# Performance work log

Measured on AMD Instinct MI355X. Metric: run time of the kernel, lower is better.

Reference implementation:

```python
"""One inference step of a hybrid diffusion / flow-matching backbone (context as an un-noised prefix).

Trunk (DEPTH layers, shared weights for both request groups):
  even layer: x += gate * W_out[ silu(g_A) * BiRGLRU(conv4(x_A)) | silu(g_B) * BiRetention(q,k,v) ]
  odd layer : x += gate * W_out[ silu(g_C) * Re(FFT2_grouped(x_C)) | silu(g_D) * (B * conv3(C * x_D)) ]
  all branch inputs come from ONE combined input projection of adaLN-modulated RMSNorm(x);
  final RMSNorm. Latent tokens use (shift, scale, gate) from SiLU(c); context tokens from SiLU(c_ctx).

Inputs:
  x_prompt  (BATCH, SEQ, D_MODEL)           context tokens of new requests (group i)
  x_sample  (DEC_BATCH, DEC_SEQ, D_MODEL)   noisy latent tokens, flattened GRID_W-wide grid (group ii)
  state_lru (DEC_BATCH, N_EVEN, 2, BRANCH)  cached final context RG-LRU states (fwd, bwd) per even layer
  state_ret (DEC_BATCH, N_EVEN, 2, RET_HEADS, RET_HEAD_DIM, RET_HEAD_DIM)  cached final context retention states
  c (DEC_BATCH, D_MODEL) conditioning; c_ctx (D_MODEL,) learned context modulation vector; weights.
Returns the tuple (y_prompt, y_sample, new_state_lru, new_state_ret):
  y_prompt      (BATCH, SEQ, D_MODEL)
  y_sample      (DEC_BATCH, DEC_SEQ, D_MODEL)
  new_state_lru (BATCH, N_EVEN, 2, BRANCH)
  new_state_ret (BATCH, N_EVEN, 2, RET_HEADS, RET_HEAD_DIM, RET_HEAD_DIM)
"""
import jax, jax.numpy as jnp
from jax import lax


D_MODEL = 2048
BATCH = 32
SEQ = 256
DEPTH = 2
DEC_BATCH = 8
DEC_SEQ = 2048

GRID_W = 64
BRANCH = D_MODEL // 2
N_SLICES = 6
N_DIR = 2
N_EVEN = (DEPTH + 1) // 2
N_ODD = DEPTH // 2
LRU_HEADS = 8
LRU_HEAD_DIM = BRANCH // LRU_HEADS
LRU_CONV = 4
LRU_C = 8.0
RET_HEADS = 8
RET_HEAD_DIM = BRANCH // RET_HEADS
RET_CHUNK = 128
FOURIER_GROUPS = 4
SCONV = 3
ROPE_BASE = 10000.0
EPS = 1e-6


def rmsnorm(x, g):
    xf = x.astype(jnp.float32)
    y = xf * lax.rsqrt(jnp.mean(xf * xf, axis=-1, keepdims=True) + EPS)
    return (y * g.astype(jnp.float32)).astype(x.dtype)


def modulation(cond, ada_w, ada_b):
    m = jax.nn.silu(cond) @ ada_w + ada_b
    shift, scale, gate = jnp.split(m[:, None, :], 3, axis=-1)
    return shift, scale, gate


def dwconv(x, w, pad_lo, pad_hi):
    return lax.conv_general_dilated(
        x, w.astype(x.dtype)[:, None, :], window_strides=(1,), padding=[(pad_lo, pad_hi)],
        dimension_numbers=('NWC', 'WIO', 'NWC'), feature_group_count=x.shape[-1])


def grid_rope(n_tokens):
    rows = n_tokens // GRID_W
    row = jnp.repeat(jnp.arange(rows, dtype=jnp.float32), GRID_W)
    col = jnp.tile(jnp.arange(GRID_W, dtype=jnp.float32), rows)
    n_freq = RET_HEAD_DIM // 4
    freqs = ROPE_BASE ** (-jnp.arange(n_freq, dtype=jnp.float32) / n_freq)
    ang = jnp.concatenate([row[:, None] * freqs, col[:, None] * freqs], axis=-1)
    return jnp.cos(ang), jnp.sin(ang)


def apply_rope(x, cos, sin):
    x1, x2 = jnp.split(x, 2, axis=-1)
    cs, sn = cos[:, None, :], sin[:, None, :]
    return jnp.concatenate([x1 * cs - x2 * sn, x1 * sn + x2 * cs], axis=-1)


def linear_scan(a, b, h0):
    def comb(l, r):
        return l[0] * r[0], r[0] * l[1] + r[1]
    a_cum, h = lax.associative_scan(comb, (a, b), axis=1)
    return h + a_cum * h0[:, None, :]


def rglru_dir(u, h0, lam, w_r, b_r, w_i, b_i):
    bsz, t, w = u.shape
    uh = u.reshape(bsz, t, LRU_HEADS, LRU_HEAD_DIM)
    r = jax.nn.sigmoid(jnp.einsum('bthi,hij->bthj', uh, w_r).reshape(bsz, t, w) + b_r)
    i = jax.nn.sigmoid(jnp.einsum('bthi,hij->bthj', uh, w_i).reshape(bsz, t, w) + b_i)
    log_a = -LRU_C * r * jax.nn.softplus(-lam.astype(jnp.float32))
    a = jnp.exp(log_a)
    norm_in = jnp.sqrt(-jnp.expm1(2.0 * log_a))
    h = linear_scan(a, norm_in * (i * u), h0)
    return h, h[:, -1]


def lru_mixer(xa, h0s, conv_w, conv_b, lam, w_r, b_r, w_i, b_i):
    u = (dwconv(xa, conv_w, 2, 1) + conv_b).astype(jnp.float32)
    h0s = h0s.astype(jnp.float32)
    hf, sf = rglru_dir(u, h0s[:, 0], lam[0], w_r[0], b_r[0], w_i[0], b_i[0])
    hb, sb = rglru_dir(jnp.flip(u, 1), h0s[:, 1], lam[1], w_r[1], b_r[1], w_i[1], b_i[1])
    return hf + jnp.flip(hb, 1), jnp.stack([sf, sb], axis=1)


def retention_dir(q, k, v, s0, log_g):
    bsz, nh, t, d = q.shape
    n_chunks = t // RET_CHUNK
    idx = jnp.arange(RET_CHUNK, dtype=jnp.float32)
    diff = idx[:, None] - idx[None, :]
    mask = jnp.where(diff >= 0, jnp.exp(log_g[:, None, None] * jnp.maximum(diff, 0.0)), 0.0)
    q_dec = jnp.exp(log_g[:, None] * (idx + 1.0))[..., None]
    k_dec = jnp.exp(log_g[:, None] * (RET_CHUNK - 1.0 - idx))[..., None]
    chunk_dec = jnp.exp(log_g * RET_CHUNK)[:, None, None]

    def to_chunks(z):
        return z.reshape(bsz, nh, n_chunks, RET_CHUNK, d).transpose(2, 0, 1, 3, 4)

    def step(s, qkv):
        qi, ki, vi = qkv
        scores = jnp.einsum('bhid,bhjd->bhij', qi, ki) * mask
        o = jnp.einsum('bhij,bhje->bhie', scores, vi) + jnp.einsum('bhid,bhde->bhie', qi * q_dec, s)
        s = s * chunk_dec + jnp.einsum('bhjd,bhje->bhde', ki * k_dec, vi)
        return s, o

    s_fin, oc = lax.scan(step, s0, (to_chunks(q), to_chunks(k), to_chunks(v)))
    o = oc.transpose(1, 2, 0, 3, 4).reshape(bsz, nh, t, d)
    return o, s_fin


def retention_mixer(q, k, v, s0s, ret_decay, ret_norm_g, rope):
    bsz, t, w = q.shape
    shp = (bsz, t, RET_HEADS, RET_HEAD_DIM)
    qh = q.astype(jnp.float32).reshape(shp)
    kh = k.astype(jnp.float32).reshape(shp) * (RET_HEAD_DIM ** -0.5)
    vh = v.astype(jnp.float32).reshape(shp)
    if rope is not None:
        qh = apply_rope(qh, *rope)
        kh = apply_rope(kh, *rope)
    qh, kh, vh = (z.transpose(0, 2, 1, 3) for z in (qh, kh, vh))
    log_g = jax.nn.log_sigmoid(ret_decay.astype(jnp.float32))
    s0s = s0s.astype(jnp.float32)
    of, sf = retention_dir(qh, kh, vh, s0s[:, 0], log_g[0])
    ob, sb = retention_dir(jnp.flip(qh, 2), jnp.flip(kh, 2), jnp.flip(vh, 2), s0s[:, 1], log_g[1])
    o = (of + jnp.flip(ob, 2)).transpose(0, 2, 1, 3)
    o = o * lax.rsqrt(jnp.mean(o * o, axis=-1, keepdims=True) + EPS)
    o = o.reshape(bsz, t, w) * ret_norm_g.astype(jnp.float32)
    return o, jnp.stack([sf, sb], axis=1)


def fourier_mixer(u):
    bsz, t, w = u.shape
    ug = u.astype(jnp.float32).reshape(bsz, t, FOURIER_GROUPS, w // FOURIER_GROUPS)
    y = jnp.fft.fftn(ug, axes=(1, 3), norm='ortho').real
    return y.reshape(bsz, t, w)


def shortconv_mixer(gb, gc, xd, conv_w):
    return (gb * dwconv(gc * xd, conv_w, 1, 1)).astype(jnp.float32)


def layer_lru_retention(x, cond, h0_lru, s0_ret, rope, norm_g, ada_w, ada_b, w_in, w_out,
                        conv_w, conv_b, lam, w_r, b_r, w_i, b_i, ret_decay, ret_norm_g):
    shift, scale, gate = modulation(cond, ada_w, ada_b)
    h = rmsnorm(x, norm_g) * (1.0 + scale) + shift
    xa, ga, q, k, v, gb = jnp.split(h @ w_in, N_SLICES, axis=-1)
    ya, s_lru = lru_mixer(xa, h0_lru, conv_w, conv_b, lam, w_r, b_r, w_i, b_i)
    yb, s_ret = retention_mixer(q, k, v, s0_ret, ret_decay, ret_norm_g, rope)
    y = jnp.concatenate([ya * jax.nn.silu(ga.astype(jnp.float32)),
                         yb * jax.nn.silu(gb.astype(jnp.float32))], axis=-1).astype(x.dtype)
    return x + gate * (y @ w_out), s_lru, s_ret


def layer_fourier_shortconv(x, cond, norm_g, ada_w, ada_b, w_in, w_out, conv_w):
    shift, scale, gate = modulation(cond, ada_w, ada_b)
    h = rmsnorm(x, norm_g) * (1.0 + scale) + shift
    xc, gc, bd, cd, xd, gd = jnp.split(h @ w_in, N_SLICES, axis=-1)
    yc = fourier_mixer(xc)
    yd = shortconv_mixer(bd, cd, xd, conv_w)
    y = jnp.concatenate([yc * jax.nn.silu(gc.astype(jnp.float32)),
                         yd * jax.nn.silu(gd.astype(jnp.float32))], axis=-1).astype(x.dtype)
    return x + gate * (y @ w_out)


def setup_inputs(seed: int = 0) -> dict:
    key = jax.random.key(seed)
    ks = iter(jax.random.split(key, 32))
    f32 = jnp.float32

    def nrm(shape, s):
        return s * jax.random.normal(next(ks), shape, f32)

    W, D = BRANCH, D_MODEL
    x_prompt = nrm((BATCH, SEQ, D), 1.0)
    x_sample = nrm((DEC_BATCH, DEC_SEQ, D), 1.0)
    state_lru = nrm((DEC_BATCH, N_EVEN, N_DIR, W), 0.5)
    state_ret = nrm((DEC_BATCH, N_EVEN, N_DIR, RET_HEADS, RET_HEAD_DIM, RET_HEAD_DIM), 1.0)
    c = nrm((DEC_BATCH, D), 1.0)
    c_ctx = nrm((D,), 1.0)
    norm_g = 1.0 + nrm((DEPTH, D), 0.02)
    ada_w = nrm((DEPTH, D, 3 * D), 0.5 * D ** -0.5)
    ada_b = nrm((DEPTH, 3 * D), 0.01)
    w_in = nrm((DEPTH, D, N_SLICES * W), D ** -0.5)
    w_out = nrm((DEPTH, 2 * W, D), (2 * W) ** -0.5)
    lru_conv_w = nrm((N_EVEN, LRU_CONV, W), LRU_CONV ** -0.5)
    lru_conv_b = nrm((N_EVEN, W), 0.01)
    a_c = jax.random.uniform(next(ks), (N_EVEN, N_DIR, W), f32, 0.9, 0.999)
    a = a_c ** (1.0 / LRU_C)
    lru_lambda = jnp.log(a) - jnp.log1p(-a)
    lru_w_r = nrm((N_EVEN, N_DIR, LRU_HEADS, LRU_HEAD_DIM, LRU_HEAD_DIM), LRU_HEAD_DIM ** -0.5)
    lru_b_r = nrm((N_EVEN, N_DIR, W), 0.01)
    lru_w_i = nrm((N_EVEN, N_DIR, LRU_HEADS, LRU_HEAD_DIM, LRU_HEAD_DIM), LRU_HEAD_DIM ** -0.5)
    lru_b_i = nrm((N_EVEN, N_DIR, W), 0.01)
    expo = 5.0 + jnp.arange(RET_HEADS, dtype=f32)
    ret_decay = jnp.log(2.0 ** expo - 1.0) + nrm((N_EVEN, N_DIR, RET_HEADS), 0.1)
    ret_norm_g = 1.0 + nrm((N_EVEN, W), 0.02)
    sconv_w = nrm((N_ODD, SCONV, W), SCONV ** -0.5)
    final_norm_g = 1.0 + nrm((D,), 0.02)
    return {'x_prompt': x_prompt, 'x_sample': x_sample, 'state_lru': state_lru, 'state_ret': state_ret,
            'c': c, 'c_ctx': c_ctx, 'norm_g': norm_g, 'ada_w': ada_w, 'ada_b': ada_b,
            'w_in': w_in, 'w_out': w_out, 'lru_conv_w': lru_conv_w, 'lru_conv_b': lru_conv_b,
            'lru_lambda': lru_lambda, 'lru_w_r': lru_w_r, 'lru_b_r': lru_b_r, 'lru_w_i': lru_w_i,
            'lru_b_i': lru_b_i, 'ret_decay': ret_decay, 'ret_norm_g': ret_norm_g,
            'sconv_w': sconv_w, 'final_norm_g': final_norm_g}


def reference(x_prompt, x_sample, state_lru, state_ret, c, c_ctx, norm_g, ada_w, ada_b, w_in, w_out,
              lru_conv_w, lru_conv_b, lru_lambda, lru_w_r, lru_b_r, lru_w_i, lru_b_i,
              ret_decay, ret_norm_g, sconv_w, final_norm_g):
    rope = grid_rope(x_sample.shape[1])
    cond_ctx = c_ctx[None, :]
    b_ctx = x_prompt.shape[0]
    zero_lru = jnp.zeros((b_ctx, N_DIR, BRANCH), jnp.float32)
    zero_ret = jnp.zeros((b_ctx, N_DIR, RET_HEADS, RET_HEAD_DIM, RET_HEAD_DIM), jnp.float32)
    xp, xs = x_prompt, x_sample
    lru_states, ret_states = [], []
    for l in range(DEPTH):
        j = l // 2
        shared = (norm_g[l], ada_w[l], ada_b[l], w_in[l], w_out[l])
        if l % 2 == 0:
            mix = (lru_conv_w[j], lru_conv_b[j], lru_lambda[j], lru_w_r[j], lru_b_r[j],
                   lru_w_i[j], lru_b_i[j], ret_decay[j], ret_norm_g[j])
            xp, s_lru, s_ret = layer_lru_retention(xp, cond_ctx, zero_lru, zero_ret, None, *shared, *mix)
            xs, _, _ = layer_lru_retention(xs, c, state_lru[:, j], state_ret[:, j], rope, *shared, *mix)
            lru_states.append(s_lru)
            ret_states.append(s_ret)
        else:
            xp = layer_fourier_shortconv(xp, cond_ctx, *shared, sconv_w[j])
            xs = layer_fourier_shortconv(xs, c, *shared, sconv_w[j])
    y_prompt = rmsnorm(xp, final_norm_g)
    y_sample = rmsnorm(xs, final_norm_g)
    new_state_lru = jnp.stack(lru_states, axis=1).astype(x_prompt.dtype)
    new_state_ret = jnp.stack(ret_states, axis=1).astype(x_prompt.dtype)
    return (y_prompt, y_sample, new_state_lru, new_state_ret)
```

## Files before the change

### kernel.hip

```cpp
#include <hip/hip_runtime.h>
#include <hip/hip_cooperative_groups.h>
#include <cstdio>
namespace cg = cooperative_groups;

#ifndef MK_PER_PHASE_LAUNCH
#define MK_PER_PHASE_LAUNCH 0
#endif

#define LAS __attribute__((address_space(3)))
typedef unsigned short bf16_t;
typedef short bf16x8 __attribute__((ext_vector_type(8)));
typedef float f32x4 __attribute__((ext_vector_type(4)));
typedef float f32x2 __attribute__((ext_vector_type(2)));
typedef unsigned u32x4 __attribute__((ext_vector_type(4)));
typedef unsigned u32x2 __attribute__((ext_vector_type(2)));

constexpr int D = 2048, WB = 1024, NTOK = 24576, NPR = 8192;
constexpr int LDS_BYTES = 147456;
constexpr float EPSV = 1e-6f;
constexpr float LOG2E = 1.4426950408889634f;
constexpr size_t SLICE_ELEMS = (size_t)NTOK * WB;

constexpr size_t WS_CTL = 0;
constexpr size_t WS_MOD = 65536;
constexpr size_t WS_WG = WS_MOD + 524288;
constexpr size_t WS_ROPE = WS_WG + (1u << 20);
constexpr size_t WS_TAB1 = WS_ROPE + (1u << 20);
constexpr size_t WS_TAB2P = WS_TAB1 + (256u << 10);
constexpr size_t WS_TAB2S = WS_TAB2P + (256u << 10);
constexpr size_t WS_CARR = WS_TAB2S + (16u << 20);
constexpr size_t WS_WIN = WS_CARR + (6u << 20);
constexpr size_t WS_WOUT = WS_WIN + (48u << 20);
constexpr size_t WS_P = WS_WOUT + (16u << 20);
constexpr size_t WS_H = WS_P + (288ull << 20);
constexpr size_t WS_END = WS_H + (96ull << 20);
constexpr size_t OUT_SLRU = (size_t)NTOK * D;
constexpr size_t OUT_SRET = OUT_SLRU + 65536;

struct Params {
    const float *x_prompt, *x_sample, *state_lru, *state_ret, *c, *c_ctx, *norm_g, *ada_w, *ada_b, *w_in, *w_out,
        *lru_conv_w, *lru_conv_b, *lru_lambda, *lru_w_r, *lru_b_r, *lru_w_i, *lru_b_i, *ret_decay, *ret_norm_g, *sconv_w, *final_norm_g;
    float* out; unsigned char* ws; int ph_lo, ph_hi;
};

__device__ __forceinline__ unsigned pk2(float lo, float hi) { unsigned r; asm("v_cvt_pk_bf16_f32 %0, %1, %2" : "=v"(r) : "v"(lo), "v"(hi)); return r; }
__device__ __forceinline__ bf16_t f2bf(float f) { return (bf16_t)(pk2(f, 0.f) & 0xffffu); }
__device__ __forceinline__ float bflo(unsigned u) { return __uint_as_float(u << 16); }
__device__ __forceinline__ float bfhi(unsigned u) { return __uint_as_float(u & 0xffff0000u); }
__device__ __forceinline__ float sigm(float x) { return __builtin_amdgcn_rcpf(1.f + __expf(-x)); }
__device__ __forceinline__ float silu(float x) { return x * sigm(x); }
__device__ __forceinline__ float wave_sum(float v) {
#pragma unroll
    for (int o = 1; o < 64; o <<= 1) v += __shfl_xor(v, o);
    return v;
}
#define LDS_FENCE() asm volatile("s_waitcnt lgkmcnt(0)" ::: "memory")

namespace pg8 {
constexpr int BM = 256, BK = 64, HALF = 128, HTB = HALF * BK * 2, STAGE_BYTES = 8 * HTB;
__device__ __forceinline__ int lds_byte(int r, int c) { const int st = (r >> 4) * 2 + (c >> 5), rr = r & 15, cc = c & 31, ob = rr * 64 + cc * 2; return st * 1024 + (ob ^ (((ob >> 9) & 1) << 5)); }
__device__ __forceinline__ void stage_rc(int b, int& R, int& C) { const int st = b / 1024, sb = b % 1024, swz = sb ^ (((sb >> 9) & 1) << 5); R = (st >> 1) * 16 + swz / 64; C = (st & 1) * 32 + (swz % 64) / 2; }
__device__ __forceinline__ int perm32(int rho) { const int n = rho >> 4, i = rho & 15; return 8 * (i >> 2) + 4 * n + (i & 3); }

struct GUnit { const char* A; const char* B; long coff; int aux, aux2; };
struct GCfg { int lda, ldb, nt, ksplit; long ksoff; };

template <class Epi, class Sched>
__device__ __forceinline__ void gemm_phase(LAS unsigned char* lds, const GCfg g, const Sched& S, const Epi& E) {
    const int tid = threadIdx.x, wid = __builtin_amdgcn_readfirstlane(tid >> 6), lane = tid & 63, wr = wid >> 2, wc = wid & 3, fr = lane & 15, fq = lane >> 4;
    const int nt = g.nt;
    unsigned voffA[2], voffB[2];
#pragma unroll
    for (int i = 0; i < 2; ++i) { int R, C; stage_rc(tid * 16 + i * 8192, R, C); const int Rb = Epi::PERM ? ((R & ~31) + perm32(R & 31)) : R;
        voffA[i] = (unsigned)(R * g.lda + C) * 2u; voffB[i] = (unsigned)(Rb * g.ldb + C) * 2u; }
    const size_t kstep = (size_t)(BK * 2);
    const size_t hstepA = (size_t)HALF * g.lda * 2, hstepB = (size_t)HALF * g.ldb * 2;
    const unsigned ldsw = (unsigned)wid * 1024u;
    const int aoff = lds_byte(wr * 64 + fr, fq * 8), boff = lds_byte(wc * 32 + fr, fq * 8);
#define PG8_AKT(base, t) ((base) + (size_t)(t) * kstep + ((t) >= g.ksplit ? g.ksoff : 0l))
#define PG8_SA(b, h) (((b) * 2 + (h)) * HTB)
#define PG8_SB(b, h) ((4 + (b) * 2 + (h)) * HTB)
#define PG8_STAGE(bufoff, gbase, voff) do { _Pragma("unroll") for (int _i = 0; _i < 2; ++_i) \
        __builtin_amdgcn_global_load_lds((const unsigned*)((const char*)(gbase) + (voff)[_i]), (LAS unsigned*)(lds + (bufoff) + ldsw + _i * 8192), 16, 0, 0); } while (0)
#define PG8_LDA(dst, b, h) do { _Pragma("unroll") for (int m = 0; m < 4; ++m) _Pragma("unroll") for (int k = 0; k < 2; ++k) dst[m][k] = *(const LAS bf16x8*)(lds + PG8_SA(b, h) + aoff + m * 2048 + k * 1024); } while (0)
#define PG8_LDB(dst, b, h) do { _Pragma("unroll") for (int n = 0; n < 2; ++n) _Pragma("unroll") for (int k = 0; k < 2; ++k) dst[n][k] = *(const LAS bf16x8*)(lds + PG8_SB(b, h) + boff + n * 2048 + k * 1024); } while (0)
#define PG8_MMA(ai, bj, At, Bt) do { __builtin_amdgcn_s_setprio(1); _Pragma("unroll") for (int m = 0; m < 4; ++m) _Pragma("unroll") for (int n = 0; n < 2; ++n) _Pragma("unroll") for (int k = 0; k < 2; ++k) \
        acc[ai][bj][m][n] = __builtin_amdgcn_mfma_f32_16x16x32_bf16(Bt[n][k], At[m][k], acc[ai][bj][m][n], 0, 0, 0); __builtin_amdgcn_s_setprio(0); } while (0)
#define PG8_WAIT_V(n) asm volatile("s_waitcnt vmcnt(" #n ")" ::: "memory")
#define PG8_WAIT_L(n) asm volatile("s_waitcnt lgkmcnt(" #n ")" ::: "memory")
#define PG8_BAR __builtin_amdgcn_s_barrier()
#define PG8_SCHED __builtin_amdgcn_sched_barrier(0)
    GUnit cur, nxt; int ui = 0;
    if (!S.next(0, cur)) return;
    f32x4 acc[2][2][4][2];
#pragma unroll
    for (int a = 0; a < 2; ++a)
#pragma unroll
        for (int b = 0; b < 2; ++b)
#pragma unroll
            for (int m = 0; m < 4; ++m)
#pragma unroll
                for (int n = 0; n < 2; ++n) acc[a][b][m][n] = (f32x4){0.f, 0.f, 0.f, 0.f};
    bf16x8 At[4][2], B0[2][2], B1[2][2];
    const char* cA = cur.A; const char* cB = cur.B;
    PG8_STAGE(PG8_SB(0, 0), cB, voffB); PG8_STAGE(PG8_SA(0, 0), cA, voffA); PG8_STAGE(PG8_SB(0, 1), cB + hstepB, voffB); PG8_STAGE(PG8_SA(0, 1), cA + hstepA, voffA);
    if (wr == 1) PG8_BAR;
    PG8_WAIT_V(4); PG8_BAR;
    PG8_STAGE(PG8_SB(1, 0), cB + kstep, voffB); PG8_STAGE(PG8_SA(1, 0), cA + kstep, voffA); PG8_STAGE(PG8_SB(1, 1), cB + hstepB + kstep, voffB);
    PG8_WAIT_V(6); PG8_BAR;
    for (;;) {
        const bool has_next = S.next(ui + 1, nxt);
        const char* nA = has_next ? nxt.A : cA; const char* nB = has_next ? nxt.B : cB;
        for (int t = 0; t < nt; t += 2) {
            const bool last = (t == nt - 2);
            const char* a1 = PG8_AKT(cA, t + 1);
            const char* a2 = last ? nA : PG8_AKT(cA, t + 2); const char* b2 = last ? nB : cB + (size_t)(t + 2) * kstep;
            const char* a3 = a2 + kstep; const char* b3 = b2 + kstep;
            PG8_LDB(B0, 0, 0); PG8_SCHED; PG8_LDA(At, 0, 0); PG8_STAGE(PG8_SA(1, 1), a1 + hstepA, voffA);
            PG8_WAIT_L(8); PG8_BAR; PG8_WAIT_L(0); PG8_MMA(0, 0, At, B0); PG8_BAR; PG8_SCHED;
            PG8_LDB(B1, 0, 1); PG8_STAGE(PG8_SB(0, 0), b2, voffB);
            PG8_BAR; PG8_WAIT_L(0); PG8_MMA(0, 1, At, B1); PG8_BAR;
            PG8_LDA(At, 0, 1); PG8_STAGE(PG8_SA(0, 0), a2, voffA);
            PG8_BAR; PG8_WAIT_L(0); PG8_MMA(1, 0, At, B0); PG8_BAR; PG8_SCHED;
            PG8_STAGE(PG8_SB(0, 1), b2 + hstepB, voffB);
            PG8_WAIT_V(6); PG8_BAR; PG8_MMA(1, 1, At, B1); PG8_BAR;
            PG8_LDB(B0, 1, 0); PG8_SCHED; PG8_LDA(At, 1, 0); PG8_STAGE(PG8_SA(0, 1), a2 + hstepA, voffA);
            PG8_WAIT_L(8); PG8_BAR; PG8_WAIT_L(0); PG8_MMA(0, 0, At, B0); PG8_BAR; PG8_SCHED;
            PG8_LDB(B1, 1, 1); PG8_STAGE(PG8_SB(1, 0), b3, voffB);
            PG8_BAR; PG8_WAIT_L(0); PG8_MMA(0, 1, At, B1); PG8_BAR;
            PG8_LDA(At, 1, 1); PG8_STAGE(PG8_SA(1, 0), a3, voffA);
            PG8_BAR; PG8_WAIT_L(0); PG8_MMA(1, 0, At, B0); PG8_BAR; PG8_SCHED;
            PG8_STAGE(PG8_SB(1, 1), b3 + hstepB, voffB);
            PG8_WAIT_V(6); PG8_BAR; PG8_MMA(1, 1, At, B1); PG8_BAR;
        }
        E(acc, cur, wr, wc, fr, fq);
        if (!has_next) break;
#pragma unroll
        for (int a = 0; a < 2; ++a)
#pragma unroll
            for (int b = 0; b < 2; ++b)
#pragma unroll
                for (int m = 0; m < 4; ++m)
#pragma unroll
                    for (int n = 0; n < 2; ++n) acc[a][b][m][n] = (f32x4){0.f, 0.f, 0.f, 0.f};
        cur = nxt; cA = nA; cB = nB; ++ui;
    }
    PG8_WAIT_V(0);
    if (wr == 0) PG8_BAR;
    PG8_BAR;
#undef PG8_AKT
#undef PG8_SA
#undef PG8_SB
#undef PG8_STAGE
#undef PG8_LDA
#undef PG8_LDB
#undef PG8_MMA
#undef PG8_WAIT_V
#undef PG8_WAIT_L
#undef PG8_BAR
#undef PG8_SCHED
}

__device__ __forceinline__ bool mn_order(int i, int G, int c, int nM, int nN, int& pm, int& pn) {
    const int nwg = nM * nN; const long L = (long)i * G + c; if (L >= nwg) return false;
    int wgid = (int)L; { const int q = nwg / 8, r = nwg % 8, xcd = wgid % 8, off = wgid / 8; wgid = (xcd < r ? xcd * (q + 1) : r * (q + 1) + (xcd - r) * q) + off; }
    const int nig = 8 * nN, gid = wgid / nig, fm = gid * 8, gsz = (nM - fm) < 8 ? (nM - fm) : 8;
    pm = fm + ((wgid % nig) % gsz); pn = (wgid % nig) / gsz; return true;
}
struct SchedInProj {
    const char* A; const char* B; int G, c;
    __device__ __forceinline__ bool next(int i, GUnit& u) const { int pm, pn; if (!mn_order(i, G, c, NTOK / 256, 24, pm, pn)) return false;
        u.A = A + (size_t)pm * 256 * 2048 * 2; u.B = B + (size_t)pn * 256 * 2048 * 2; u.coff = (long)((size_t)(pn >> 2) * SLICE_ELEMS + (size_t)pm * 256 * 1024 + (pn & 3) * 256); u.aux = 0; u.aux2 = 0; return true; }
};
struct SchedOutProj {
    const char* A; const char* B; int G, c;
    __device__ __forceinline__ bool next(int i, GUnit& u) const { int pm, pn; if (!mn_order(i, G, c, NTOK / 256, 8, pm, pn)) return false;
        u.A = A + (size_t)pm * 256 * 1024 * 2; u.B = B + (size_t)pn * 256 * 2048 * 2; u.coff = (long)((size_t)pm * 256 * 2048 + pn * 256);
        const int r0 = pm * 256; u.aux = r0 < NPR ? 8 : ((r0 - NPR) >> 11); u.aux2 = r0 >= NPR; return true; }
};
struct SchedF1 {
    const char* Tab1; const char* X0  ; int G, c, T, nb; long pqt0;
    __device__ __forceinline__ bool next(int i, GUnit& u) const { const int ntn = T >> 8; const long L = (long)i * G + c; if (L >= (long)nb * 8 * ntn) return false;
        const int tn = (int)(L % ntn), pm = (int)((L / ntn) & 1), gq = (int)((L / (2 * ntn)) & 3), b = (int)(L / (8 * ntn));
        u.A = Tab1 + (size_t)pm * 256 * 256 * 2; u.B = X0 + ((size_t)(b * T + tn * 256) * 1024 + gq * 256) * 2;
        u.coff = pqt0 + (long)(b * 1024 + gq * 256) * (2 * T) + (long)pm * T + tn * 256; u.aux = 0; u.aux2 = 0; return true; }
};
struct SchedF2 {
    const char* Tab2; const char* PQT0; int G, c, T, nb, rowbase;
    __device__ __forceinline__ bool next(int i, GUnit& u) const { const int nm = T >> 8; const long L = (long)i * G + c; if (L >= (long)nb * 4 * nm) return false;
        const int pm = (int)(L % nm), pn = (int)((L / nm) & 3), b = (int)(L / (4 * nm));
        u.A = Tab2 + (size_t)pm * 256 * (2 * T) * 2; u.B = PQT0 + ((size_t)(b * 1024 + pn * 256) * (2 * T)) * 2;
        u.coff = (long)(SLICE_ELEMS + (size_t)(rowbase + b * T + pm * 256) * 1024 + pn * 256); u.aux = 0; u.aux2 = 0; return true; }
};

struct EpiBf16Store {
    static constexpr bool PERM = true;
    bf16_t* O; int ldc;
    __device__ __forceinline__ void operator()(const f32x4 (&acc)[2][2][4][2], const GUnit& u, int wr, int wc, int fr, int fq) const {
        bf16_t* base = O + u.coff + (size_t)(wr * 64 + fr) * ldc + wc * 32 + 8 * fq;
#pragma unroll
        for (int ai = 0; ai < 2; ++ai)
#pragma unroll
            for (int m = 0; m < 4; ++m) { bf16_t* rowp = base + (size_t)(ai * HALF + m * 16) * ldc;
#pragma unroll
                for (int bj = 0; bj < 2; ++bj) { const f32x4 v0 = acc[ai][bj][m][0], v1 = acc[ai][bj][m][1];
                    u32x4 w; w.x = pk2(v0[0], v0[1]); w.y = pk2(v0[2], v0[3]); w.z = pk2(v1[0], v1[1]); w.w = pk2(v1[2], v1[3]);
                    *(u32x4*)(rowp + bj * HALF) = w; } }
    }
};
struct EpiSiluInPlace {
    static constexpr bool PERM = true;
    bf16_t* O;
    __device__ __forceinline__ void operator()(const f32x4 (&acc)[2][2][4][2], const GUnit& u, int wr, int wc, int fr, int fq) const {
        bf16_t* base = O + u.coff + (size_t)(wr * 64 + fr) * 1024 + wc * 32 + 8 * fq;
#pragma unroll
        for (int ai = 0; ai < 2; ++ai)
#pragma unroll
            for (int m = 0; m < 4; ++m) { bf16_t* rowp = base + (size_t)(ai * HALF + m * 16) * 1024;
#pragma unroll
                for (int bj = 0; bj < 2; ++bj) { const f32x4 v0 = acc[ai][bj][m][0], v1 = acc[ai][bj][m][1];
                    const u32x4 gv = *(const u32x4*)(rowp + bj * HALF);
                    u32x4 w; w.x = pk2(v0[0] * silu(bflo(gv.x)), v0[1] * silu(bfhi(gv.x))); w.y = pk2(v0[2] * silu(bflo(gv.y)), v0[3] * silu(bfhi(gv.y)));
                    w.z = pk2(v1[0] * silu(bflo(gv.z)), v1[1] * silu(bfhi(gv.z))); w.w = pk2(v1[2] * silu(bflo(gv.w)), v1[3] * silu(bfhi(gv.w)));
                    *(u32x4*)(rowp + bj * HALF) = w; } }
    }
};
struct EpiResid {
    static constexpr bool PERM = false;
    const float* xin0; const float* xin1; float* out; const float* gate;
    __device__ __forceinline__ void operator()(const f32x4 (&acc)[2][2][4][2], const GUnit& u, int wr, int wc, int fr, int fq) const {
        const size_t off0 = (size_t)u.coff + (size_t)(wr * 64 + fr) * 2048 + wc * 32 + 4 * fq;
        const int col0 = (int)(u.coff & 2047) + wc * 32 + 4 * fq;
        const float* xb = u.aux2 ? xin1 : xin0; const float* gp = gate + (size_t)u.aux * 6144 + col0;
        f32x4 gv[2][2];
#pragma unroll
        for (int bj = 0; bj < 2; ++bj)
#pragma unroll
            for (int n = 0; n < 2; ++n) gv[bj][n] = *(const f32x4*)(gp + bj * HALF + n * 16);
#pragma unroll
        for (int ai = 0; ai < 2; ++ai)
#pragma unroll
            for (int m = 0; m < 4; ++m) { const size_t off = off0 + (size_t)(ai * HALF + m * 16) * 2048;
#pragma unroll
                for (int bj = 0; bj < 2; ++bj)
#pragma unroll
                    for (int n = 0; n < 2; ++n) { const f32x4 xv = *(const f32x4*)(xb + off + bj * HALF + n * 16);
                        *(f32x4*)(out + off + bj * HALF + n * 16) = xv + gv[bj][n] * acc[ai][bj][m][n]; } }
    }
};
}

__device__ __forceinline__ void mod_unit(const Params& p, LAS unsigned char* lds, int u) {
    const int tid = threadIdx.x, lane = tid & 63, wave = tid >> 6;
    LAS float* scond = (LAS float*)lds;
    for (int i = tid; i < 9 * 2048; i += 512) { const int ci = i >> 11, k = i & 2047; const float v = ci < 8 ? p.c[ci * 2048 + k] : p.c_ctx[k]; scond[i] = silu(v); }
    __syncthreads();
    const int l = u / 48, n0 = (u % 48) * 128, ct = lane & 31, rg = 2 * wave + (lane >> 5);
    const float* Wp = p.ada_w + (size_t)l * 2048 * 6144 + n0 + ct * 4;
    float acc[9][4];
#pragma unroll
    for (int ci = 0; ci < 9; ++ci)
#pragma unroll
        for (int j = 0; j < 4; ++j) acc[ci][j] = 0.f;
#pragma unroll 8
    for (int k = rg; k < 2048; k += 16) {
        const f32x4 w = *(const f32x4*)(Wp + (size_t)k * 6144);
#pragma unroll
        for (int ci = 0; ci < 9; ++ci) { const float s = scond[ci * 2048 + k]; acc[ci][0] += s * w[0]; acc[ci][1] += s * w[1]; acc[ci][2] += s * w[2]; acc[ci][3] += s * w[3]; }
    }
#pragma unroll
    for (int ci = 0; ci < 9; ++ci)
#pragma unroll
        for (int j = 0; j < 4; ++j) acc[ci][j] += __shfl_xor(acc[ci][j], 32);
    __syncthreads();
    LAS float* red = (LAS float*)lds;
    if (lane < 32) {
#pragma unroll
        for (int ci = 0; ci < 9; ++ci)
#pragma unroll
            for (int j = 0; j < 4; ++j) red[(wave * 32 + ct) * 36 + ci * 4 + j] = acc[ci][j];
    }
    __syncthreads();
    float* mod = (float*)(p.ws + WS_MOD);
    for (int o = tid; o < 9 * 128; o += 512) { const int ci = o >> 7, col = o & 127, ct2 = col >> 2, j = col & 3; float s = 0.f;
#pragma unroll
        for (int w = 0; w < 8; ++w) s += red[(w * 32 + ct2) * 36 + ci * 4 + j];
        mod[(size_t)(l * 9 + ci) * 6144 + n0 + col] = s + p.ada_b[l * 6144 + n0 + col]; }
    __syncthreads();
}
__device__ __forceinline__ void transpose_item(const float* Wm, int K, int N, bf16_t* WT, LAS float* scr, int item, int lane) {
    const int nblk = N / 64, kb = item / nblk, nb = item % nblk, k0 = 64 * kb, n0 = 64 * nb;
#pragma unroll 8
    for (int i = 0; i < 64; ++i) scr[i * 65 + lane] = Wm[(size_t)(k0 + i) * N + n0 + lane];
    LDS_FENCE();
    const int cc = lane & 7;
#pragma unroll
    for (int j = 0; j < 8; ++j) { const int n = (lane >> 3) + 8 * j; const LAS float* s = scr + (8 * cc) * 65 + n;
        u32x4 o; o.x = pk2(s[0 * 65], s[1 * 65]); o.y = pk2(s[2 * 65], s[3 * 65]); o.z = pk2(s[4 * 65], s[5 * 65]); o.w = pk2(s[6 * 65], s[7 * 65]);
        *(u32x4*)(WT + (size_t)(n0 + n) * K + k0 + 8 * cc) = o; }
    LDS_FENCE();
}
__device__ __forceinline__ void ph0_prep(const Params& p, LAS unsigned char* lds) {
    const int tid = threadIdx.x, lane = tid & 63, wave = tid >> 6, G = gridDim.x, bid = blockIdx.x;
    for (int u = bid; u < 96; u += G) mod_unit(p, lds, u);
    { LAS float* scr = (LAS float*)(lds + wave * 16640);
      const int gw = bid * 8 + wave, NGW = G * 8;
      bf16_t* WinT = (bf16_t*)(p.ws + WS_WIN); bf16_t* WoutT = (bf16_t*)(p.ws + WS_WOUT);
      constexpr int I_IN = 32 * 96, I_OUT = 32 * 32;
      for (int it = gw; it < 2 * I_IN + 2 * I_OUT; it += NGW) {
          int r = it;
          if (r < 2 * I_IN) { const int l = r / I_IN; r -= l * I_IN; transpose_item(p.w_in + (size_t)l * 2048 * 6144, 2048, 6144, WinT + (size_t)l * 6144 * 2048, scr, r, lane); }
          else { r -= 2 * I_IN; const int l = r / I_OUT; r -= l * I_OUT; transpose_item(p.w_out + (size_t)l * 2048 * 2048, 2048, 2048, WoutT + (size_t)l * 2048 * 2048, scr, r, lane); }
      } }
    const int gt = bid * 512 + tid, NT = G * 512;
    { bf16_t* Wg = (bf16_t*)(p.ws + WS_WG);
      for (int idx = gt; idx < 8 * 512 * 128; idx += NT) { const int i = idx & 127, n = (idx >> 7) & 511, h = idx >> 16, g = n >> 7, j = n & 127;
          const float* src = (g & 1) ? p.lru_w_i : p.lru_w_r; const int dir = g >> 1;
          Wg[idx] = f2bf(src[((size_t)(dir * 8 + h) * 128 + i) * 128 + j]); } }
    { float* rc = (float*)(p.ws + WS_ROPE); float* rs = rc + 2048 * 64;
      for (int idx = gt; idx < 2048 * 64; idx += NT) { const int f = idx & 63, t = idx >> 6; const float pos = (f < 32) ? (float)(t >> 6) : (float)(t & 63);
          const float fr = powf(10000.0f, -(float)(f & 31) / 32.0f); const float ang = pos * fr; rc[idx] = cosf(ang); rs[idx] = sinf(ang); } }
    { bf16_t* T1 = (bf16_t*)(p.ws + WS_TAB1);
      for (int i8 = gt; i8 < 512 * 256 / 8; i8 += NT) { const int j = (i8 * 8) >> 8, c0 = (i8 * 8) & 255; float v[8];
#pragma unroll
          for (int e = 0; e < 8; ++e) { const int m = ((j & 255) * (c0 + e)) & 255; const float a = (float)m * (2.0f / 256.0f); v[e] = (j < 256 ? cospif(a) : sinpif(a)) * 0.0625f; }
          u32x4 o; o.x = pk2(v[0], v[1]); o.y = pk2(v[2], v[3]); o.z = pk2(v[4], v[5]); o.w = pk2(v[6], v[7]); *(u32x4*)(T1 + (size_t)i8 * 8) = o; } }
#pragma unroll
    for (int which = 0; which < 2; ++which) {
        const int T = which ? 2048 : 256; const int sh = which ? 12 : 9;
        bf16_t* T2 = (bf16_t*)(p.ws + (which ? WS_TAB2S : WS_TAB2P)); const float sc = which ? 0.02209708691207961f : 0.0625f;
        for (int i8 = gt; i8 < T * 2 * T / 8; i8 += NT) { const int k1 = (i8 * 8) >> sh, c0 = (i8 * 8) & (2 * T - 1); float v[8];
#pragma unroll
            for (int e = 0; e < 8; ++e) { const int col = c0 + e, t = col & (T - 1); const int m = (k1 * t) & (T - 1); const float a = (float)m * (2.0f / (float)T);
                v[e] = (col < T ? cospif(a) : -sinpif(a)) * sc; }
            u32x4 o; o.x = pk2(v[0], v[1]); o.y = pk2(v[2], v[3]); o.z = pk2(v[4], v[5]); o.w = pk2(v[6], v[7]); *(u32x4*)(T2 + (size_t)i8 * 8) = o; }
    }
}

__device__ __forceinline__ void normmod_phase(const Params& p, const float* x0, const float* x1  , int l) {
    const int tid = threadIdx.x, lane = tid & 63, wave = tid >> 6;
    const float* mod = (const float*)(p.ws + WS_MOD) + (size_t)l * 9 * 6144; const float* ng = p.norm_g + l * 2048;
    bf16_t* H = (bf16_t*)(p.ws + WS_H);
    for (int row = blockIdx.x * 8 + wave; row < NTOK; row += gridDim.x * 8) {
        const float* xr = (row < NPR ? x0 : x1) + (size_t)row * D; const int ci = row < NPR ? 8 : ((row - NPR) >> 11);
        f32x4 v[8]; float ss = 0.f;
#pragma unroll
        for (int j = 0; j < 8; ++j) { v[j] = *(const f32x4*)(xr + 4 * lane + 256 * j); ss += (v[j][0] * v[j][0] + v[j][1] * v[j][1]) + (v[j][2] * v[j][2] + v[j][3] * v[j][3]); }
        const float rstd = 1.0f / sqrtf(wave_sum(ss) * (1.0f / 2048.0f) + EPSV);
        const float* sh = mod + (size_t)ci * 6144; const float* sc = sh + 2048;
#pragma unroll
        for (int j = 0; j < 8; ++j) { const int col = 4 * lane + 256 * j; const f32x4 g = *(const f32x4*)(ng + col), s1 = *(const f32x4*)(sc + col), s0 = *(const f32x4*)(sh + col);
            const f32x4 hv = (v[j] * rstd * g) * (1.0f + s1) + s0;
            u32x2 o; o.x = pk2(hv[0], hv[1]); o.y = pk2(hv[2], hv[3]); *(u32x2*)(H + (size_t)row * D + col) = o; }
    }
}

__device__ __forceinline__ int ret_slot(int seq, int h, int dir, int ch) { return seq < 32 ? (((seq * 8 + h) * 2 + dir) * 2 + ch) : (1024 + ((((seq - 32) * 8 + h) * 2 + dir) * 16 + ch)); }
__device__ __forceinline__ void ret_chain(const Params& p, LAS unsigned char* lds, int seq, int h, int dir, int eh) {
    const int tid = threadIdx.x, lane = tid & 63, w = tid >> 6, q = lane >> 4, fr = lane & 15;
    LAS unsigned char* Kt = lds;
    LAS unsigned char* Vt = lds + 34816;
    const bool smp = seq >= 32; const int nch = smp ? 16 : 2; const int rb = smp ? NPR + (seq - 32) * 2048 : seq * 256;
    const bf16_t* Pk = (const bf16_t*)(p.ws + WS_P) + 3 * SLICE_ELEMS; const bf16_t* Pv = (const bf16_t*)(p.ws + WS_P) + 4 * SLICE_ELEMS;
    bf16_t* Sbuf = (bf16_t*)(p.ws + WS_H);
    const float* ropeC = (const float*)(p.ws + WS_ROPE); const float* ropeS = ropeC + 2048 * 64;
    const float lg2 = -log1pf(expf(-p.ret_decay[dir * 8 + h])) * LOG2E;
    const float cd = exp2f(lg2 * 128.0f);
    f32x4 acc[4];
    if (smp) { const float* S0 = p.state_ret + (size_t)(((seq - 32) * 2 + dir) * 8 + h) * 16384;
#pragma unroll
        for (int nb = 0; nb < 4; ++nb)
#pragma unroll
            for (int r = 0; r < 4; ++r) acc[nb][r] = S0[(16 * w + 4 * q + r) * 128 + 64 * eh + 16 * nb + fr]; }
    else {
#pragma unroll
        for (int nb = 0; nb < 4; ++nb) acc[nb] = (f32x4){0.f, 0.f, 0.f, 0.f}; }
    for (int step = 0; step < nch; ++step) {
        const int ch = dir ? nch - 1 - step : step;
        { bf16_t* Sd = Sbuf + (size_t)ret_slot(seq, h, dir, ch) * 16384;
#pragma unroll
          for (int nb = 0; nb < 4; ++nb) { u32x2 v; v.x = pk2(acc[nb][0], acc[nb][1]); v.y = pk2(acc[nb][2], acc[nb][3]);
              *(u32x2*)(Sd + (64 * eh + 16 * nb + fr) * 128 + 16 * w + 4 * q) = v; } }
        { const int tp = tid & 63, fg = tid >> 6, f0 = fg * 8; float o1[2][8], o2[2][8];
#pragma unroll
          for (int tk = 0; tk < 2; ++tk) { const int tl = 2 * tp + tk; const size_t row = (size_t)(rb + ch * 128 + tl);
              const u32x4 a = *(const u32x4*)(Pk + row * 1024 + h * 128 + f0), b = *(const u32x4*)(Pk + row * 1024 + h * 128 + 64 + f0);
              const float x1[8] = {bflo(a.x), bfhi(a.x), bflo(a.y), bfhi(a.y), bflo(a.z), bfhi(a.z), bflo(a.w), bfhi(a.w)};
              const float x2[8] = {bflo(b.x), bfhi(b.x), bflo(b.y), bfhi(b.y), bflo(b.z), bfhi(b.z), bflo(b.w), bfhi(b.w)};
              const float dec = exp2f(lg2 * (float)(dir ? tl : 127 - tl)) * 0.08838834764831845f;
              if (smp) { const int t = ch * 128 + tl; const f32x4 c0 = *(const f32x4*)(ropeC + t * 64 + f0), c1 = *(const f32x4*)(ropeC + t * 64 + f0 + 4), s0 = *(const f32x4*)(ropeS + t * 64 + f0), s1 = *(const f32x4*)(ropeS + t * 64 + f0 + 4);
#pragma unroll
                  for (int j = 0; j < 8; ++j) { const float cs = j < 4 ? c0[j & 3] : c1[j & 3], sn = j < 4 ? s0[j & 3] : s1[j & 3]; o1[tk][j] = (x1[j] * cs - x2[j] * sn) * dec; o2[tk][j] = (x1[j] * sn + x2[j] * cs) * dec; } }
              else {
#pragma unroll
                  for (int j = 0; j < 8; ++j) { o1[tk][j] = x1[j] * dec; o2[tk][j] = x2[j] * dec; } } }
#pragma unroll
          for (int j = 0; j < 8; ++j) { *(LAS unsigned*)(Kt + (f0 + j) * 272 + tp * 4) = pk2(o1[0][j], o1[1][j]); *(LAS unsigned*)(Kt + (64 + f0 + j) * 272 + tp * 4) = pk2(o2[0][j], o2[1][j]); }
          const size_t row0 = (size_t)(rb + ch * 128 + 2 * tp);
          const u32x4 va = *(const u32x4*)(Pv + row0 * 1024 + h * 128 + 64 * eh + f0), vb = *(const u32x4*)(Pv + (row0 + 1) * 1024 + h * 128 + 64 * eh + f0);
          const unsigned wa[4] = {va.x, va.y, va.z, va.w}, wb[4] = {vb.x, vb.y, vb.z, vb.w};
#pragma unroll
          for (int j = 0; j < 4; ++j) { *(LAS unsigned*)(Vt + (f0 + 2 * j) * 272 + tp * 4) = (wa[j] & 0xffffu) | (wb[j] << 16); *(LAS unsigned*)(Vt + (f0 + 2 * j + 1) * 272 + tp * 4) = (wa[j] >> 16) | (wb[j] & 0xffff0000u); } }
        __syncthreads();
#pragma unroll
        for (int nb = 0; nb < 4; ++nb) acc[nb] = acc[nb] * cd;
#pragma unroll
        for (int ks = 0; ks < 4; ++ks) { const bf16x8 A = *(const LAS bf16x8*)(Kt + (16 * w + fr) * 272 + (32 * ks + 8 * q) * 2);
#pragma unroll
            for (int nb = 0; nb < 4; ++nb) { const bf16x8 B = *(const LAS bf16x8*)(Vt + (16 * nb + fr) * 272 + (32 * ks + 8 * q) * 2); acc[nb] = __builtin_amdgcn_mfma_f32_16x16x32_bf16(A, B, acc[nb], 0, 0, 0); } }
        __syncthreads();
    }
    if (!smp) { float* So = p.out + OUT_SRET + (size_t)((seq * 2 + dir) * 8 + h) * 16384;
#pragma unroll
        for (int nb = 0; nb < 4; ++nb)
#pragma unroll
            for (int r = 0; r < 4; ++r) So[(16 * w + 4 * q + r) * 128 + 64 * eh + 16 * nb + fr] = acc[nb][r]; }
}

__device__ __forceinline__ void ret_out_unit(const Params& p, LAS unsigned char* lds, int gch, int h) {
    const int tid = threadIdx.x, lane = tid & 63, w = tid >> 6, q = lane >> 4, fr = lane & 15;
    LAS unsigned char* Qs = lds; LAS unsigned char* Ks = lds + 34816; LAS unsigned char* Vt = lds + 2 * 34816; LAS unsigned char* Pw = lds + 3 * 34816 + w * 4352;
    const bool smp = gch >= 64; const int seq = smp ? 32 + ((gch - 64) >> 4) : (gch >> 1); const int ch = smp ? ((gch - 64) & 15) : (gch & 1);
    const size_t row0 = (size_t)gch * 128;
    const bf16_t* Pq = (const bf16_t*)(p.ws + WS_P) + 2 * SLICE_ELEMS; const bf16_t* Pk = Pq + SLICE_ELEMS; const bf16_t* Pv = Pk + SLICE_ELEMS; bf16_t* Pg = (bf16_t*)(p.ws + WS_P) + 5 * SLICE_ELEMS;
    const bf16_t* Sbuf = (const bf16_t*)(p.ws + WS_H);
    const float* ropeC = (const float*)(p.ws + WS_ROPE); const float* ropeS = ropeC + 2048 * 64;
    const float lgf = -log1pf(expf(-p.ret_decay[h])) * LOG2E, lgb = -log1pf(expf(-p.ret_decay[8 + h])) * LOG2E;
#pragma unroll
    for (int rep = 0; rep < 2; ++rep) { const int it = tid + 512 * rep, fg = it & 7, tl = it >> 3, f0 = fg * 8; const size_t row = row0 + tl;
#pragma unroll
        for (int which = 0; which < 2; ++which) { const bf16_t* src = which ? Pk : Pq; LAS unsigned char* dst = which ? Ks : Qs; const float scl = which ? 0.08838834764831845f : 1.0f;
            const u32x4 a = *(const u32x4*)(src + row * 1024 + h * 128 + f0), b = *(const u32x4*)(src + row * 1024 + h * 128 + 64 + f0);
            const float x1[8] = {bflo(a.x), bfhi(a.x), bflo(a.y), bfhi(a.y), bflo(a.z), bfhi(a.z), bflo(a.w), bfhi(a.w)};
            const float x2[8] = {bflo(b.x), bfhi(b.x), bflo(b.y), bfhi(b.y), bflo(b.z), bfhi(b.z), bflo(b.w), bfhi(b.w)};
            float o1[8], o2[8];
            if (smp) { const int t = ch * 128 + tl; const f32x4 c0 = *(const f32x4*)(ropeC + t * 64 + f0), c1 = *(const f32x4*)(ropeC + t * 64 + f0 + 4), s0 = *(const f32x4*)(ropeS + t * 64 + f0), s1 = *(const f32x4*)(ropeS + t * 64 + f0 + 4);
#pragma unroll
                for (int j = 0; j < 8; ++j) { const float cs = j < 4 ? c0[j & 3] : c1[j & 3], sn = j < 4 ? s0[j & 3] : s1[j & 3]; o1[j] = (x1[j] * cs - x2[j] * sn) * scl; o2[j] = (x1[j] * sn + x2[j] * cs) * scl; } }
            else {
#pragma unroll
                for (int j = 0; j < 8; ++j) { o1[j] = x1[j] * scl; o2[j] = x2[j] * scl; } }
            u32x4 w1, w2; w1.x = pk2(o1[0], o1[1]); w1.y = pk2(o1[2], o1[3]); w1.z = pk2(o1[4], o1[5]); w1.w = pk2(o1[6], o1[7]);
            w2.x = pk2(o2[0], o2[1]); w2.y = pk2(o2[2], o2[3]); w2.z = pk2(o2[4], o2[5]); w2.w = pk2(o2[6], o2[7]);
            *(LAS u32x4*)(dst + tl * 272 + f0 * 2) = w1; *(LAS u32x4*)(dst + tl * 272 + (64 + f0) * 2) = w2; } }
#pragma unroll
    for (int rep = 0; rep < 2; ++rep) { const int it = tid + 512 * rep, tp = it & 63, eg = it >> 6, e0 = eg * 8; const size_t row = row0 + 2 * tp;
        const u32x4 va = *(const u32x4*)(Pv + row * 1024 + h * 128 + e0), vb = *(const u32x4*)(Pv + (row + 1) * 1024 + h * 128 + e0);
        const unsigned wa[4] = {va.x, va.y, va.z, va.w}, wb[4] = {vb.x, vb.y, vb.z, vb.w};
#pragma unroll
        for (int j = 0; j < 4; ++j) { *(LAS unsigned*)(Vt + (e0 + 2 * j) * 272 + tp * 4) = (wa[j] & 0xffffu) | (wb[j] << 16); *(LAS unsigned*)(Vt + (e0 + 2 * j + 1) * 272 + tp * 4) = (wa[j] >> 16) | (wb[j] & 0xffff0000u); } }
    __syncthreads();
    bf16x8 aQ[4];
#pragma unroll
    for (int ks = 0; ks < 4; ++ks) aQ[ks] = *(const LAS bf16x8*)(Qs + (16 * w + fr) * 272 + (32 * ks + 8 * q) * 2);
#pragma unroll
    for (int nb = 0; nb < 8; ++nb) { f32x4 s = (f32x4){0.f, 0.f, 0.f, 0.f};
#pragma unroll
        for (int ks = 0; ks < 4; ++ks) { const bf16x8 B = *(const LAS bf16x8*)(Ks + (16 * nb + fr) * 272 + (32 * ks + 8 * q) * 2); s = __builtin_amdgcn_mfma_f32_16x16x32_bf16(aQ[ks], B, s, 0, 0, 0); }
#pragma unroll
        for (int r = 0; r < 4; ++r) { const int dlt = (16 * w + 4 * q + r) - (16 * nb + fr);
            const float m = dlt > 0 ? exp2f(lgf * (float)dlt) : (dlt < 0 ? exp2f(lgb * (float)(-dlt)) : 2.0f);
            *(LAS bf16_t*)(Pw + (4 * q + r) * 272 + (16 * nb + fr) * 2) = f2bf(s[r] * m); } }
    LDS_FENCE(); __builtin_amdgcn_wave_barrier();
    f32x4 o[8];
#pragma unroll
    for (int eb = 0; eb < 8; ++eb) o[eb] = (f32x4){0.f, 0.f, 0.f, 0.f};
#pragma unroll
    for (int ks = 0; ks < 4; ++ks) { const bf16x8 A = *(const LAS bf16x8*)(Pw + fr * 272 + (32 * ks + 8 * q) * 2);
#pragma unroll
        for (int eb = 0; eb < 8; ++eb) { const bf16x8 B = *(const LAS bf16x8*)(Vt + (16 * eb + fr) * 272 + (32 * ks + 8 * q) * 2); o[eb] = __builtin_amdgcn_mfma_f32_16x16x32_bf16(A, B, o[eb], 0, 0, 0); } }
#pragma unroll
    for (int dir = 0; dir < 2; ++dir) { const bf16_t* Sd = Sbuf + (size_t)ret_slot(seq, h, dir, ch) * 16384; const float lg = dir ? lgb : lgf;
        float dec[4];
#pragma unroll
        for (int r = 0; r < 4; ++r) { const int tl = 16 * w + 4 * q + r; dec[r] = exp2f(lg * (float)(dir ? 128 - tl : tl + 1)); }
#pragma unroll
        for (int eb = 0; eb < 8; ++eb) { f32x4 s = (f32x4){0.f, 0.f, 0.f, 0.f};
#pragma unroll
            for (int ks = 0; ks < 4; ++ks) { const bf16x8 B = *(const bf16x8*)(Sd + (16 * eb + fr) * 128 + 32 * ks + 8 * q); s = __builtin_amdgcn_mfma_f32_16x16x32_bf16(aQ[ks], B, s, 0, 0, 0); }
#pragma unroll
            for (int r = 0; r < 4; ++r) o[eb][r] += dec[r] * s[r]; } }
    float rstd[4];
#pragma unroll
    for (int r = 0; r < 4; ++r) { float ss = 0.f;
#pragma unroll
        for (int eb = 0; eb < 8; ++eb) ss += o[eb][r] * o[eb][r];
        ss += __shfl_xor(ss, 1); ss += __shfl_xor(ss, 2); ss += __shfl_xor(ss, 4); ss += __shfl_xor(ss, 8);
        rstd[r] = 1.0f / sqrtf(ss * (1.0f / 128.0f) + EPSV); }
    LDS_FENCE(); __builtin_amdgcn_wave_barrier();
#pragma unroll
    for (int eb = 0; eb < 8; ++eb) { const int e = 16 * eb + fr; const float g = p.ret_norm_g[h * 128 + e];
#pragma unroll
        for (int r = 0; r < 4; ++r) { const size_t row = row0 + 16 * w + 4 * q + r; const float gt = bflo((unsigned)Pg[row * 1024 + h * 128 + e]);
            *(LAS bf16_t*)(Pw + (4 * q + r) * 272 + e * 2) = f2bf(o[eb][r] * rstd[r] * g * silu(gt)); } }
    LDS_FENCE(); __builtin_amdgcn_wave_barrier();
#pragma unroll
    for (int it = 0; it < 4; ++it) { const int rr = q + 4 * it; const u32x4 v = *(const LAS u32x4*)(Pw + rr * 272 + fr * 16);
        *(u32x4*)(Pg + (row0 + 16 * w + rr) * 1024 + h * 128 + fr * 8) = v; }
    __syncthreads();
}

template <bool FWD>
__device__ __forceinline__ void tile_scan(float (&a)[4][4], float (&b)[4][4], int q, int lane, float& Atot, float& Btot) {
    float As[4], Bs[4], At[4], Bt[4], Ae[4], Be[4];
#pragma unroll
    for (int mb = 0; mb < 4; ++mb) {
        if (FWD) { float A = a[mb][0], B = b[mb][0];
#pragma unroll
            for (int r = 1; r < 4; ++r) { B = B * a[mb][r] + b[mb][r]; A *= a[mb][r]; } As[mb] = A; Bs[mb] = B; }
        else { float A = a[mb][3], B = b[mb][3];
#pragma unroll
            for (int r = 2; r >= 0; --r) { B = B * a[mb][r] + b[mb][r]; A *= a[mb][r]; } As[mb] = A; Bs[mb] = B; }
    }
    const int n1 = FWD ? lane - 16 : lane + 16, n2 = FWD ? lane - 32 : lane + 32;
    const bool v1 = FWD ? (q >= 1) : (q <= 2), v2 = FWD ? (q >= 2) : (q <= 1);
#pragma unroll
    for (int mb = 0; mb < 4; ++mb) {
        const float A1 = __shfl(As[mb], n1), B1 = __shfl(Bs[mb], n1);
        if (v1) { Bs[mb] = B1 * As[mb] + Bs[mb]; As[mb] = A1 * As[mb]; }
        const float A2 = __shfl(As[mb], n2), B2 = __shfl(Bs[mb], n2);
        if (v2) { Bs[mb] = B2 * As[mb] + Bs[mb]; As[mb] = A2 * As[mb]; }
    }
    const int ntot = FWD ? (lane & 15) + 48 : (lane & 15);
#pragma unroll
    for (int mb = 0; mb < 4; ++mb) { At[mb] = __shfl(As[mb], ntot); Bt[mb] = __shfl(Bs[mb], ntot);
        const float ae = __shfl(As[mb], n1), be = __shfl(Bs[mb], n1); Ae[mb] = v1 ? ae : 1.0f; Be[mb] = v1 ? be : 0.0f; }
    float Ac = 1.0f, Bc = 0.0f;
#pragma unroll
    for (int i = 0; i < 4; ++i) { const int mb = FWD ? i : 3 - i;
        float cum = Ac * Ae[mb], hh = Bc * Ae[mb] + Be[mb];
#pragma unroll
        for (int j = 0; j < 4; ++j) { const int r = FWD ? j : 3 - j; hh = a[mb][r] * hh + b[mb][r]; cum = cum * a[mb][r]; b[mb][r] = hh; a[mb][r] = cum; }
        Bc = Bc * At[mb] + Bt[mb]; Ac = Ac * At[mb]; }
    Atot = Ac; Btot = Bc;
}
__device__ __forceinline__ void lru_pass1_unit(const Params& p, LAS unsigned char* lds, int gt, int h) {
    const int tid = threadIdx.x, lane = tid & 63, w = tid >> 6, q = lane >> 4, fr = lane & 15;
    LAS float* Uf = (LAS float*)lds;
    LAS unsigned char* Ub = lds + 33792;
    LAS unsigned char* Ot = lds + 33792 + 17408;
    const bf16_t* xa = (const bf16_t*)(p.ws + WS_P);
    const int T = gt < 128 ? 256 : 2048, t0 = gt < 128 ? (gt & 3) * 64 : ((gt - 128) & 31) * 64; const size_t row0 = (size_t)gt * 64;
    { const int c2 = tid & 63, tg = tid >> 6, hc = h * 128 + 2 * c2;
      const f32x2 w0 = *(const f32x2*)(p.lru_conv_w + hc), w1 = *(const f32x2*)(p.lru_conv_w + 1024 + hc), w2 = *(const f32x2*)(p.lru_conv_w + 2048 + hc), w3 = *(const f32x2*)(p.lru_conv_w + 3072 + hc), bb = *(const f32x2*)(p.lru_conv_b + hc);
      float x0[11], x1[11];
#pragma unroll
      for (int i = 0; i < 11; ++i) { const int tl = tg * 8 - 2 + i, tt = t0 + tl; unsigned v = 0u; if (tt >= 0 && tt < T) v = *(const unsigned*)(xa + (size_t)((long)row0 + tl) * 1024 + hc); x0[i] = bflo(v); x1[i] = bfhi(v); }
#pragma unroll
      for (int j = 0; j < 8; ++j) { const float u0 = w0[0] * x0[j] + w1[0] * x0[j + 1] + w2[0] * x0[j + 2] + w3[0] * x0[j + 3] + bb[0];
          const float u1 = w0[1] * x1[j] + w1[1] * x1[j + 1] + w2[1] * x1[j + 2] + w3[1] * x1[j + 3] + bb[1]; const int tl = tg * 8 + j;
          *(LAS f32x2*)(Uf + tl * 132 + 2 * c2) = (f32x2){u0, u1}; *(LAS unsigned*)(Ub + tl * 272 + 4 * c2) = pk2(u0, u1); } }
    __syncthreads();
    float ga[4][4][4];
    { bf16x8 aU[4][4];
#pragma unroll
      for (int mb = 0; mb < 4; ++mb)
#pragma unroll
          for (int ks = 0; ks < 4; ++ks) aU[mb][ks] = *(const LAS bf16x8*)(Ub + (16 * mb + fr) * 272 + (32 * ks + 8 * q) * 2);
      const bf16_t* Wg = (const bf16_t*)(p.ws + WS_WG) + (size_t)h * 512 * 128;
#pragma unroll
      for (int g = 0; g < 4; ++g) { bf16x8 bW[4];
#pragma unroll
          for (int ks = 0; ks < 4; ++ks) bW[ks] = *(const bf16x8*)(Wg + (size_t)(g * 128 + 16 * w + fr) * 128 + 32 * ks + 8 * q);
#pragma unroll
          for (int mb = 0; mb < 4; ++mb) { f32x4 s = (f32x4){0.f, 0.f, 0.f, 0.f};
#pragma unroll
              for (int ks = 0; ks < 4; ++ks) s = __builtin_amdgcn_mfma_f32_16x16x32_bf16(aU[mb][ks], bW[ks], s, 0, 0, 0);
              ga[g][mb][0] = s[0]; ga[g][mb][1] = s[1]; ga[g][mb][2] = s[2]; ga[g][mb][3] = s[3]; } } }
    const int hc = h * 128 + 16 * w + fr;
    const float kf = -8.0f * LOG2E * log1pf(expf(-p.lru_lambda[hc])), kb = -8.0f * LOG2E * log1pf(expf(-p.lru_lambda[1024 + hc]));
    const float brf = p.lru_b_r[hc], bif = p.lru_b_i[hc], brb = p.lru_b_r[1024 + hc], bib = p.lru_b_i[1024 + hc];
#pragma unroll
    for (int mb = 0; mb < 4; ++mb)
#pragma unroll
        for (int r = 0; r < 4; ++r) { const float uu = Uf[(16 * mb + 4 * q + r) * 132 + 16 * w + fr];
            const float af = exp2f(kf * sigm(ga[0][mb][r] + brf)), bf_ = sqrtf(fmaxf(1.0f - af * af, 0.0f)) * sigm(ga[1][mb][r] + bif) * uu;
            const float ab = exp2f(kb * sigm(ga[2][mb][r] + brb)), bb_ = sqrtf(fmaxf(1.0f - ab * ab, 0.0f)) * sigm(ga[3][mb][r] + bib) * uu;
            ga[0][mb][r] = af; ga[1][mb][r] = bf_; ga[2][mb][r] = ab; ga[3][mb][r] = bb_; }
    float Af, Bf, Ab, Bb;
    tile_scan<true>(ga[0], ga[1], q, lane, Af, Bf);
    tile_scan<false>(ga[2], ga[3], q, lane, Ab, Bb);
#pragma unroll
    for (int mb = 0; mb < 4; ++mb)
#pragma unroll
        for (int r = 0; r < 4; ++r) { const int off = (16 * mb + 4 * q + r) * 272 + (16 * w + fr) * 2;
            *(LAS bf16_t*)(Ot + off) = f2bf(ga[1][mb][r] + ga[3][mb][r]); *(LAS bf16_t*)(Ot + 17408 + off) = f2bf(ga[0][mb][r]); *(LAS bf16_t*)(Ot + 2 * 17408 + off) = f2bf(ga[2][mb][r]); }
    if (q == 0) { float* carr = (float*)(p.ws + WS_CARR);
        *(f32x2*)(carr + ((size_t)(gt * 2 + 0) * 1024 + hc) * 2) = (f32x2){Af, Bf}; *(f32x2*)(carr + ((size_t)(gt * 2 + 1) * 1024 + hc) * 2) = (f32x2){Ab, Bb}; }
    __syncthreads();
    bf16_t* L = (bf16_t*)p.out;
#pragma unroll
    for (int k = 0; k < 6; ++k) { const int idx = tid + 512 * k, tile = idx >> 10, rem = idx & 1023, row = rem >> 4, chk = rem & 15;
        const u32x4 v = *(const LAS u32x4*)(Ot + tile * 17408 + row * 272 + chk * 16);
        *(u32x4*)(L + (size_t)tile * SLICE_ELEMS + (row0 + row) * 1024 + h * 128 + chk * 8) = v; }
    __syncthreads();
}
__device__ __forceinline__ void lru_pass2_unit(const Params& p, int gt, int half) {
    const int tid = threadIdx.x, c4 = half * 512 + (tid & 127) * 4, rg = tid >> 7;
    const bool prm = gt < 128; const int seq = prm ? (gt >> 2) : 32 + ((gt - 128) >> 5); const int ti = prm ? (gt & 3) : ((gt - 128) & 31); const int nT = prm ? 4 : 32; const int gt0 = gt - ti;
    const float* carr = (const float*)(p.ws + WS_CARR);
    f32x4 hf = (f32x4){0.f, 0.f, 0.f, 0.f}, hb = hf;
    if (!prm) { hf = *(const f32x4*)(p.state_lru + (size_t)((seq - 32) * 2 + 0) * 1024 + c4); hb = *(const f32x4*)(p.state_lru + (size_t)((seq - 32) * 2 + 1) * 1024 + c4); }
    for (int k = 0; k < ti; ++k) { const float* cp = carr + ((size_t)((gt0 + k) * 2 + 0) * 1024 + c4) * 2; const f32x4 c0 = *(const f32x4*)cp, c1 = *(const f32x4*)(cp + 4);
        hf[0] = c0[0] * hf[0] + c0[1]; hf[1] = c0[2] * hf[1] + c0[3]; hf[2] = c1[0] * hf[2] + c1[1]; hf[3] = c1[2] * hf[3] + c1[3]; }
    for (int k = nT - 1; k > ti; --k) { const float* cp = carr + ((size_t)((gt0 + k) * 2 + 1) * 1024 + c4) * 2; const f32x4 c0 = *(const f32x4*)cp, c1 = *(const f32x4*)(cp + 4);
        hb[0] = c0[0] * hb[0] + c0[1]; hb[1] = c0[2] * hb[1] + c0[3]; hb[2] = c1[0] * hb[2] + c1[1]; hb[3] = c1[2] * hb[3] + c1[3]; }
    if (prm && rg == 0) {
        if (ti == nT - 1) { const float* cp = carr + ((size_t)(gt * 2 + 0) * 1024 + c4) * 2; const f32x4 c0 = *(const f32x4*)cp, c1 = *(const f32x4*)(cp + 4);
            *(f32x4*)(p.out + OUT_SLRU + (size_t)(seq * 2 + 0) * 1024 + c4) = (f32x4){c0[0] * hf[0] + c0[1], c0[2] * hf[1] + c0[3], c1[0] * hf[2] + c1[1], c1[2] * hf[3] + c1[3]}; }
        if (ti == 0) { const float* cp = carr + ((size_t)(gt * 2 + 1) * 1024 + c4) * 2; const f32x4 c0 = *(const f32x4*)cp, c1 = *(const f32x4*)(cp + 4);
            *(f32x4*)(p.out + OUT_SLRU + (size_t)(seq * 2 + 1) * 1024 + c4) = (f32x4){c0[0] * hb[0] + c0[1], c0[2] * hb[1] + c0[3], c1[0] * hb[2] + c1[1], c1[2] * hb[3] + c1[3]}; }
    }
    const bf16_t* L = (const bf16_t*)p.out; bf16_t* Pga = (bf16_t*)(p.ws + WS_P) + SLICE_ELEMS;
#pragma unroll 4
    for (int i = 0; i < 16; ++i) { const size_t off = ((size_t)gt * 64 + rg * 16 + i) * 1024 + c4;
        const u32x2 s = *(const u32x2*)(L + off), af = *(const u32x2*)(L + SLICE_ELEMS + off), ab = *(const u32x2*)(L + 2 * SLICE_ELEMS + off), g = *(const u32x2*)(Pga + off);
        const float y0 = (bflo(s.x) + bflo(af.x) * hf[0] + bflo(ab.x) * hb[0]) * silu(bflo(g.x)), y1 = (bfhi(s.x) + bfhi(af.x) * hf[1] + bfhi(ab.x) * hb[1]) * silu(bfhi(g.x));
        const float y2 = (bflo(s.y) + bflo(af.y) * hf[2] + bflo(ab.y) * hb[2]) * silu(bflo(g.y)), y3 = (bfhi(s.y) + bfhi(af.y) * hf[3] + bfhi(ab.y) * hb[3]) * silu(bfhi(g.y));
        u32x2 o; o.x = pk2(y0, y1); o.y = pk2(y2, y3); *(u32x2*)(Pga + off) = o; }
}

__device__ __forceinline__ void sconv_unit(const Params& p, int gt, int half) {
    const int tid = threadIdx.x, c4 = half * 512 + (tid & 127) * 4, rg = tid >> 7;
    const int T = gt < 128 ? 256 : 2048, t0 = (gt < 128 ? (gt & 3) : ((gt - 128) & 31)) * 64;
    const bf16_t* P = (const bf16_t*)(p.ws + WS_P); const bf16_t* Pb = P + 2 * SLICE_ELEMS; const bf16_t* Pc = P + 3 * SLICE_ELEMS; const bf16_t* Px = P + 4 * SLICE_ELEMS; bf16_t* Pg = (bf16_t*)(p.ws + WS_P) + 5 * SLICE_ELEMS;
    const f32x4 w0 = *(const f32x4*)(p.sconv_w + c4), w1 = *(const f32x4*)(p.sconv_w + 1024 + c4), w2 = *(const f32x4*)(p.sconv_w + 2048 + c4);
    const int tl0 = rg * 16;
    f32x4 vprev, vcur, vnext;
    auto loadv = [&](int tl) -> f32x4 { const int tt = t0 + tl; if (tt < 0 || tt >= T) return (f32x4){0.f, 0.f, 0.f, 0.f};
        const size_t off = (size_t)((long)gt * 64 + tl) * 1024 + c4; const u32x2 c = *(const u32x2*)(Pc + off), x = *(const u32x2*)(Px + off);
        return (f32x4){bflo(c.x) * bflo(x.x), bfhi(c.x) * bfhi(x.x), bflo(c.y) * bflo(x.y), bfhi(c.y) * bfhi(x.y)}; };
    vprev = loadv(tl0 - 1); vcur = loadv(tl0);
#pragma unroll 4
    for (int i = 0; i < 16; ++i) { const int tl = tl0 + i; vnext = loadv(tl + 1);
        const size_t off = ((size_t)gt * 64 + tl) * 1024 + c4; const u32x2 b = *(const u32x2*)(Pb + off), g = *(const u32x2*)(Pg + off);
        const f32x4 cv = w0 * vprev + w1 * vcur + w2 * vnext;
        u32x2 o; o.x = pk2(bflo(b.x) * cv[0] * silu(bflo(g.x)), bfhi(b.x) * cv[1] * silu(bfhi(g.x))); o.y = pk2(bflo(b.y) * cv[2] * silu(bflo(g.y)), bfhi(b.y) * cv[3] * silu(bfhi(g.y)));
        *(u32x2*)(Pg + off) = o; vprev = vcur; vcur = vnext; }
}

__device__ __forceinline__ void final_norm_phase(const Params& p) {
    const int tid = threadIdx.x, lane = tid & 63, wave = tid >> 6;
    for (int row = blockIdx.x * 8 + wave; row < NTOK; row += gridDim.x * 8) {
        float* xr = p.out + (size_t)row * D; f32x4 v[8]; float ss = 0.f;
#pragma unroll
        for (int j = 0; j < 8; ++j) { v[j] = *(const f32x4*)(xr + 4 * lane + 256 * j); ss += (v[j][0] * v[j][0] + v[j][1] * v[j][1]) + (v[j][2] * v[j][2] + v[j][3] * v[j][3]); }
        const float rstd = 1.0f / sqrtf(wave_sum(ss) * (1.0f / 2048.0f) + EPSV);
#pragma unroll
        for (int j = 0; j < 8; ++j) { const int col = 4 * lane + 256 * j; const f32x4 g = *(const f32x4*)(p.final_norm_g + col); *(f32x4*)(xr + col) = v[j] * rstd * g; }
    }
}


#define XB_TMO      128
#define XB_XCNT(j)  (256  + 64 * (j))
#define XB_XSUB(j)  (1280 + 64 * (j))
#define XB_XGEN(j)  (2304 + 64 * (j))
#define XB_TOP      3328
#define XB_TOPGEN   3392
#define XCD_BAR_WORDS 3456
#define XB_SPIN_CAP (1u << 18)
__device__ __forceinline__ unsigned xb_ld(unsigned* p)              { return __hip_atomic_load(p, __ATOMIC_RELAXED, __HIP_MEMORY_SCOPE_AGENT); }
__device__ __forceinline__ unsigned xb_add(unsigned* p, unsigned v) { return __hip_atomic_fetch_add(p, v, __ATOMIC_RELAXED, __HIP_MEMORY_SCOPE_AGENT); }
__device__ __forceinline__ unsigned xb_xcc_id() { return (unsigned)__builtin_amdgcn_s_getreg((3 << 11) | 20) & 0xFu; }
#define XB_SPIN(cond, bar) do { unsigned _sp = 0; while (cond) { __builtin_amdgcn_s_sleep(1); \
    if ((++_sp & 255u) == 0u) { if (xb_ld(&(bar)[XB_TMO])) break; if (_sp > XB_SPIN_CAP) { atomicAdd(&(bar)[XB_TMO], 1u); break; } } } } while (0)
struct XcdBarrier { unsigned* bar; unsigned x; volatile LAS unsigned* st; };
__device__ __forceinline__ XcdBarrier xcd_barrier_post(unsigned* bar, volatile LAS unsigned* st) {
    XcdBarrier b; b.bar = bar; b.x = xb_xcc_id(); b.st = st;
    if (threadIdx.x == 0) (void)xb_add(&bar[XB_XCNT(b.x)], 1u);
    return b;
}
__device__ __forceinline__ void xcd_barrier_complete(unsigned* bar, unsigned x, unsigned& nloc, unsigned& nx) {
    const unsigned G = gridDim.x * gridDim.y * gridDim.z;
    unsigned sum, cnt, mine, sp = 0u;
    for (;;) {
        sum = 0u; cnt = 0u; mine = 0u;
#pragma unroll
        for (unsigned j = 0; j < 16; ++j) { const unsigned c = xb_ld(&bar[XB_XCNT(j)]); sum += c; cnt += (c > 0u) ? 1u : 0u; mine = (j == x) ? c : mine; }
        if (sum == G) break;
        __builtin_amdgcn_s_sleep(1);
        if ((++sp & 255u) == 0u) { if (xb_ld(&bar[XB_TMO])) break; if (sp > XB_SPIN_CAP) { atomicAdd(&bar[XB_TMO], 1u); break; } }
    }
    nloc = mine > 0u ? mine : 1u; nx = cnt > 0u ? cnt : 1u;
}
__device__ __forceinline__ void xcd_barrier(const XcdBarrier& b) {
    asm volatile("s_waitcnt vmcnt(0)" ::: "memory");
    __syncthreads();
    if (threadIdx.x == 0) {
        unsigned* bar = b.bar;
        __builtin_amdgcn_s_waitcnt(0);
        unsigned nloc = b.st[0], nx = b.st[1];
        if (nloc == 0u) { xcd_barrier_complete(bar, b.x, nloc, nx); b.st[0] = nloc; b.st[1] = nx; }
        const unsigned old = xb_add(&bar[XB_XSUB(b.x)], 1u);
        const unsigned gen = old / nloc;
        if (old + 1u == (gen + 1u) * nloc) {
            __builtin_amdgcn_fence(__ATOMIC_RELEASE, "agent");
            asm volatile("s_waitcnt vmcnt(0)" ::: "memory");
            const unsigned og = xb_add(&bar[XB_TOP], 1u);
            const unsigned tg = og / nx;
            if (og + 1u == (tg + 1u) * nx) xb_add(&bar[XB_TOPGEN], 1u);
            else XB_SPIN(xb_ld(&bar[XB_TOPGEN]) == tg, bar);
            __builtin_amdgcn_fence(__ATOMIC_ACQUIRE, "agent");
            xb_add(&bar[XB_XGEN(b.x)], 1u);
            asm volatile("s_waitcnt vmcnt(0)" ::: "memory");
        } else {
            XB_SPIN(xb_ld(&bar[XB_XGEN(b.x)]) == gen, bar);
            __builtin_amdgcn_fence(__ATOMIC_ACQUIRE, "agent");
            asm volatile("s_waitcnt vmcnt(0)" ::: "memory");
        }
    }
    __syncthreads();
}

constexpr int NPH = 12;
__global__ void __launch_bounds__(512, 2) mk_fwd(Params p) {
    extern __shared__ __attribute__((aligned(16))) unsigned char lds_raw[];
    LAS unsigned char* lds = (LAS unsigned char*)lds_raw;
    const int G = gridDim.x, bid = blockIdx.x;
#define IN(k) (p.ph_lo <= (k) && (k) < p.ph_hi)
    volatile LAS unsigned* MISC = (volatile LAS unsigned*)(lds + LDS_BYTES - 16);
    if (threadIdx.x < 4) MISC[threadIdx.x] = 0u;
    __syncthreads();
    const XcdBarrier xbar = xcd_barrier_post((unsigned*)(p.ws + WS_CTL), MISC);
#define SEAM(k) do { if (IN(k) && IN((k) + 1)) { if ((k) == 0) cg::this_grid().sync(); else xcd_barrier(xbar); } } while (0)
    const char* Hb = (const char*)(p.ws + WS_H);
    bf16_t* Pb = (bf16_t*)(p.ws + WS_P);
    const float* mod = (const float*)(p.ws + WS_MOD);

    if (IN(0)) ph0_prep(p, lds);
    SEAM(0);
    if (IN(1)) normmod_phase(p, p.x_prompt, p.x_sample - (size_t)NPR * D, 0);
    SEAM(1);
    if (IN(2)) { pg8::GCfg g{2048, 2048, 32, 1 << 30, 0l}; pg8::SchedInProj S{Hb, (const char*)(p.ws + WS_WIN), G, bid}; pg8::EpiBf16Store E{Pb, 1024};
        pg8::gemm_phase(lds, g, S, E); }
    SEAM(2);
    if (IN(3)) {
        for (int ci = bid; ci < 1280; ci += G) {
            if (ci < 256) { const int eh = ci & 1, dir = (ci >> 1) & 1, h = (ci >> 2) & 7, b = ci >> 5; ret_chain(p, lds, 32 + b, h, dir, eh); }
            else { const int cj = ci - 256; const int eh = cj & 1, dir = (cj >> 1) & 1, h = (cj >> 2) & 7, b = cj >> 5; ret_chain(p, lds, b, h, dir, eh); } }
        for (int u = bid; u < 3072; u += G) lru_pass1_unit(p, lds, u >> 3, u & 7);
    }
    SEAM(3);
    if (IN(4)) {
        for (int u = bid; u < 1536; u += G) ret_out_unit(p, lds, u >> 3, u & 7);
        for (int u = bid; u < 768; u += G) lru_pass2_unit(p, u >> 1, u & 1);
    }
    SEAM(4);
    if (IN(5)) { pg8::GCfg g{1024, 2048, 32, 16, (long)(4 * SLICE_ELEMS * 2) - 2048l}; pg8::SchedOutProj S{(const char*)(Pb + SLICE_ELEMS), (const char*)(p.ws + WS_WOUT), G, bid};
        pg8::EpiResid E{p.x_prompt, p.x_sample - (size_t)NPR * D, p.out, mod + 4096};
        pg8::gemm_phase(lds, g, S, E); }
    SEAM(5);
    if (IN(6)) normmod_phase(p, p.out, p.out, 1);
    SEAM(6);
    if (IN(7)) { pg8::GCfg g{2048, 2048, 32, 1 << 30, 0l}; pg8::SchedInProj S{Hb, (const char*)(p.ws + WS_WIN) + (size_t)6144 * 2048 * 2, G, bid}; pg8::EpiBf16Store E{Pb, 1024};
        pg8::gemm_phase(lds, g, S, E); }
    SEAM(7);
    if (IN(8)) {
        bf16_t* PQT = (bf16_t*)(p.ws + WS_H);
        { pg8::GCfg g{256, 1024, 4, 1 << 30, 0l}; pg8::SchedF1 S{(const char*)(p.ws + WS_TAB1), (const char*)(Pb + (size_t)NPR * 1024), G, bid, 2048, 8, (long)32 * 1024 * 512}; pg8::EpiBf16Store E{PQT, 4096};
          pg8::gemm_phase(lds, g, S, E); }
        { pg8::GCfg g{256, 1024, 4, 1 << 30, 0l}; pg8::SchedF1 S{(const char*)(p.ws + WS_TAB1), (const char*)Pb, G, bid, 256, 32, 0l}; pg8::EpiBf16Store E{PQT, 512};
          pg8::gemm_phase(lds, g, S, E); }
        for (int u = bid; u < 768; u += G) sconv_unit(p, u >> 1, u & 1);
    }
    SEAM(8);
    if (IN(9)) {
        const char* PQT = (const char*)(p.ws + WS_H);
        { pg8::GCfg g{4096, 4096, 64, 1 << 30, 0l}; pg8::SchedF2 S{(const char*)(p.ws + WS_TAB2S), PQT + (size_t)32 * 1024 * 512 * 2, G, bid, 2048, 8, NPR}; pg8::EpiSiluInPlace E{Pb};
          pg8::gemm_phase(lds, g, S, E); }
        { pg8::GCfg g{512, 512, 8, 1 << 30, 0l}; pg8::SchedF2 S{(const char*)(p.ws + WS_TAB2P), PQT, G, bid, 256, 32, 0}; pg8::EpiSiluInPlace E{Pb};
          pg8::gemm_phase(lds, g, S, E); }
    }
    SEAM(9);
    if (IN(10)) { pg8::GCfg g{1024, 2048, 32, 16, (long)(4 * SLICE_ELEMS * 2) - 2048l}; pg8::SchedOutProj S{(const char*)(Pb + SLICE_ELEMS), (const char*)(p.ws + WS_WOUT) + (size_t)2048 * 2048 * 2, G, bid};
        pg8::EpiResid E{p.out, p.out, p.out, mod + 9 * 6144 + 4096};
        pg8::gemm_phase(lds, g, S, E); }
    SEAM(10);
    if (IN(11)) final_norm_phase(p);
#undef IN
#undef SEAM
}

extern "C" void kernel_launch(void* const* d_in, const int* in_sizes, int n_in, void* d_out, int out_size, void* d_ws, size_t ws_size, hipStream_t stream) {
    static int grid = 0;
    if (grid == 0) {
        int dev = 0, cus = 0, per_cu = 0;
        if (n_in != 22 || ws_size < WS_END) { fprintf(stderr, "kernel_launch: unexpected n_in %d / ws_size %zu (need %zu)\n", n_in, ws_size, (size_t)WS_END); grid = -1; return; }
        (void)hipGetDevice(&dev); (void)hipDeviceGetAttribute(&cus, hipDeviceAttributeMultiprocessorCount, dev);
        if (hipFuncSetAttribute((const void*)mk_fwd, hipFuncAttributeMaxDynamicSharedMemorySize, LDS_BYTES) != hipSuccess) { fprintf(stderr, "kernel_launch: hipFuncSetAttribute failed\n"); grid = -1; return; }
        if (hipOccupancyMaxActiveBlocksPerMultiprocessor(&per_cu, (const void*)mk_fwd, 512, LDS_BYTES) != hipSuccess || per_cu < 1) { fprintf(stderr, "kernel_launch: occupancy query says %d blocks per CU\n", per_cu); (void)hipGetLastError(); per_cu = 1; }
        grid = cus;
        (void)per_cu;
    }
    if (grid < 0) return;
    Params p{};
    const float** pp = (const float**)&p;
    for (int i = 0; i < 22; ++i) pp[i] = (const float*)d_in[i];
    p.out = (float*)d_out; p.ws = (unsigned char*)d_ws;
    if (hipMemsetAsync((char*)d_ws + WS_CTL, 0, 65536, stream) != hipSuccess) { fprintf(stderr, "kernel_launch: hipMemsetAsync failed\n"); return; }
#if MK_PER_PHASE_LAUNCH
    for (int ph = 0; ph < NPH; ++ph) { p.ph_lo = ph; p.ph_hi = ph + 1; hipLaunchKernelGGL(mk_fwd, dim3(grid), dim3(512), LDS_BYTES, stream, p); }
#else
    p.ph_lo = 0; p.ph_hi = NPH;
    void* args[] = {&p};
    hipError_t e = hipLaunchCooperativeKernel((const void*)mk_fwd, dim3(grid), dim3(512), args, LDS_BYTES, stream);
    if (e != hipSuccess) fprintf(stderr, "kernel_launch: cooperative launch failed: %s (grid %d)\n", hipGetErrorString(e), grid);
#endif
}
```

Before: 2.730 ms.

## Fuse RoPE into in-projection epilogue and restructure retention chain with pipelined loads

Applies rotary embedding and key scaling inside the layer-0 input-projection GEMM epilogue, with a permuted q/k weight layout built during weight transpose, so the retention kernels no longer recompute RoPE. The retention chain now processes full 128-wide heads per block (no eh split), prefetches the next chunk into registers, double-buffers LDS and uses transpose reads for MFMA fragments. The LRU pass2 carry loop batches its loads eight at a time, and probe flags for split launches are added. This adds layout complexity and register pressure in exchange for less redundant rotary work and better latency hiding.

New measurement: 2.545 ms. -6.8%, faster.

```diff
diff --git a/kernel.hip b/kernel.hip
--- a/kernel.hip
+++ b/kernel.hip
@@ -3,6 +3,9 @@
 #include <cstdio>
 namespace cg = cooperative_groups;
 
+#ifndef MK_PROBE
+#define MK_PROBE -1
+#endif
 #ifndef MK_PER_PHASE_LAUNCH
 #define MK_PER_PHASE_LAUNCH 0
 #endif
@@ -40,7 +43,7 @@
 struct Params {
     const float *x_prompt, *x_sample, *state_lru, *state_ret, *c, *c_ctx, *norm_g, *ada_w, *ada_b, *w_in, *w_out,
         *lru_conv_w, *lru_conv_b, *lru_lambda, *lru_w_r, *lru_b_r, *lru_w_i, *lru_b_i, *ret_decay, *ret_norm_g, *sconv_w, *final_norm_g;
-    float* out; unsigned char* ws; int ph_lo, ph_hi;
+    float* out; unsigned char* ws; int ph_lo, ph_hi, li, pad;
 };
 
 __device__ __forceinline__ unsigned pk2(float lo, float hi) { unsigned r; asm("v_cvt_pk_bf16_f32 %0, %1, %2" : "=v"(r) : "v"(lo), "v"(hi)); return r; }
@@ -170,7 +173,7 @@
 struct SchedInProj {
     const char* A; const char* B; int G, c;
     __device__ __forceinline__ bool next(int i, GUnit& u) const { int pm, pn; if (!mn_order(i, G, c, NTOK / 256, 24, pm, pn)) return false;
-        u.A = A + (size_t)pm * 256 * 2048 * 2; u.B = B + (size_t)pn * 256 * 2048 * 2; u.coff = (long)((size_t)(pn >> 2) * SLICE_ELEMS + (size_t)pm * 256 * 1024 + (pn & 3) * 256); u.aux = 0; u.aux2 = 0; return true; }
+        u.A = A + (size_t)pm * 256 * 2048 * 2; u.B = B + (size_t)pn * 256 * 2048 * 2; u.coff = (long)((size_t)(pn >> 2) * SLICE_ELEMS + (size_t)pm * 256 * 1024 + (pn & 3) * 256); u.aux = pn >> 2; const int r0 = pm * 256; u.aux2 = r0 >= NPR ? ((r0 - NPR) & 2047) + 1 : 0; return true; }
 };
 struct SchedOutProj {
     const char* A; const char* B; int G, c;
@@ -208,6 +211,28 @@
                     *(u32x4*)(rowp + bj * HALF) = w; } }
     }
 };
+struct EpiInProjL0 {
+    static constexpr bool PERM = true;
+    bf16_t* O; const float* ropeC; const float* ropeS;
+    __device__ __forceinline__ void operator()(const f32x4 (&acc)[2][2][4][2], const GUnit& u, int wr, int wc, int fr, int fq) const {
+        bf16_t* base = O + u.coff + (size_t)(wr * 64 + fr) * 1024 + wc * 32 + 8 * fq;
+        const bool qk = (u.aux == 2 || u.aux == 3), rope = qk && u.aux2 > 0; const float scl = u.aux == 3 ? 0.08838834764831845f : 1.0f;
+        const int f0 = 16 * wc + 4 * fq;
+#pragma unroll
+        for (int ai = 0; ai < 2; ++ai)
+#pragma unroll
+            for (int m = 0; m < 4; ++m) { bf16_t* rowp = base + (size_t)(ai * HALF + m * 16) * 1024;
+                f32x4 cs = (f32x4){1.f, 1.f, 1.f, 1.f}, sn = (f32x4){0.f, 0.f, 0.f, 0.f};
+                if (rope) { const int t = (u.aux2 - 1) + ai * HALF + wr * 64 + m * 16 + fr; cs = *(const f32x4*)(ropeC + t * 64 + f0); sn = *(const f32x4*)(ropeS + t * 64 + f0); }
+#pragma unroll
+                for (int bj = 0; bj < 2; ++bj) { f32x4 v0 = acc[ai][bj][m][0], v1 = acc[ai][bj][m][1];
+                    if (qk) { const f32x4 a0 = v0, a1 = v1;
+                        v0[0] = (a0[0] * cs[0] - a0[1] * sn[0]) * scl; v0[1] = (a0[0] * sn[0] + a0[1] * cs[0]) * scl; v0[2] = (a0[2] * cs[1] - a0[3] * sn[1]) * scl; v0[3] = (a0[2] * sn[1] + a0[3] * cs[1]) * scl;
+                        v1[0] = (a1[0] * cs[2] - a1[1] * sn[2]) * scl; v1[1] = (a1[0] * sn[2] + a1[1] * cs[2]) * scl; v1[2] = (a1[2] * cs[3] - a1[3] * sn[3]) * scl; v1[3] = (a1[2] * sn[3] + a1[3] * cs[3]) * scl; }
+                    u32x4 w; w.x = pk2(v0[0], v0[1]); w.y = pk2(v0[2], v0[3]); w.z = pk2(v1[0], v1[1]); w.w = pk2(v1[2], v1[3]);
+                    *(u32x4*)(rowp + bj * HALF) = w; } }
+    }
+};
 struct EpiSiluInPlace {
     static constexpr bool PERM = true;
     bf16_t* O;
@@ -288,7 +313,8 @@
         mod[(size_t)(l * 9 + ci) * 6144 + n0 + col] = s + p.ada_b[l * 6144 + n0 + col]; }
     __syncthreads();
 }
-__device__ __forceinline__ void transpose_item(const float* Wm, int K, int N, bf16_t* WT, LAS float* scr, int item, int lane) {
+__device__ __forceinline__ int qk_perm_row(int n) { return (n >= 2048 && n < 4096) ? ((n & ~127) | ((n & 63) << 1) | ((n >> 6) & 1)) : n; }
+__device__ __forceinline__ void transpose_item(const float* Wm, int K, int N, bf16_t* WT, LAS float* scr, int item, int lane, bool qkperm) {
     const int nblk = N / 64, kb = item / nblk, nb = item % nblk, k0 = 64 * kb, n0 = 64 * nb;
 #pragma unroll 8
     for (int i = 0; i < 64; ++i) scr[i * 65 + lane] = Wm[(size_t)(k0 + i) * N + n0 + lane];
@@ -297,7 +323,8 @@
 #pragma unroll
     for (int j = 0; j < 8; ++j) { const int n = (lane >> 3) + 8 * j; const LAS float* s = scr + (8 * cc) * 65 + n;
         u32x4 o; o.x = pk2(s[0 * 65], s[1 * 65]); o.y = pk2(s[2 * 65], s[3 * 65]); o.z = pk2(s[4 * 65], s[5 * 65]); o.w = pk2(s[6 * 65], s[7 * 65]);
-        *(u32x4*)(WT + (size_t)(n0 + n) * K + k0 + 8 * cc) = o; }
+        const int nr = qkperm ? qk_perm_row(n0 + n) : n0 + n;
+        *(u32x4*)(WT + (size_t)nr * K + k0 + 8 * cc) = o; }
     LDS_FENCE();
 }
 __device__ __forceinline__ void ph0_prep(const Params& p, LAS unsigned char* lds) {
@@ -309,8 +336,8 @@
       constexpr int I_IN = 32 * 96, I_OUT = 32 * 32;
       for (int it = gw; it < 2 * I_IN + 2 * I_OUT; it += NGW) {
           int r = it;
-          if (r < 2 * I_IN) { const int l = r / I_IN; r -= l * I_IN; transpose_item(p.w_in + (size_t)l * 2048 * 6144, 2048, 6144, WinT + (size_t)l * 6144 * 2048, scr, r, lane); }
-          else { r -= 2 * I_IN; const int l = r / I_OUT; r -= l * I_OUT; transpose_item(p.w_out + (size_t)l * 2048 * 2048, 2048, 2048, WoutT + (size_t)l * 2048 * 2048, scr, r, lane); }
+          if (r < 2 * I_IN) { const int l = r / I_IN; r -= l * I_IN; transpose_item(p.w_in + (size_t)l * 2048 * 6144, 2048, 6144, WinT + (size_t)l * 6144 * 2048, scr, r, lane, l == 0); }
+          else { r -= 2 * I_IN; const int l = r / I_OUT; r -= l * I_OUT; transpose_item(p.w_out + (size_t)l * 2048 * 2048, 2048, 2048, WoutT + (size_t)l * 2048 * 2048, scr, r, lane, false); }
       } }
     const int gt = bid * 512 + tid, NT = G * 512;
     { bf16_t* Wg = (bf16_t*)(p.ws + WS_WG);
@@ -355,148 +382,122 @@
     }
 }
 
+typedef short s16x4 __attribute__((ext_vector_type(4)));
+__device__ __forceinline__ unsigned off_b(unsigned row, unsigned ch) { return 256u * row + 16u * (ch ^ (((row & 3u) << 2) | ((row >> 2) & 3u))); }
+__device__ __forceinline__ bf16x8 row_frag(LAS unsigned char* T, int rb, int s, int lane) { return *(const LAS bf16x8*)(T + off_b((unsigned)((lane & 15) + 16 * rb), (unsigned)(4 * s + (lane >> 4)))); }
+__device__ __forceinline__ bf16x8 tr_frag(LAS unsigned char* T, int r0, int r1, int c, int lane) {
+    const unsigned qq = (unsigned)(lane & 15) >> 2, pp = (unsigned)lane & 3u;
+    const s16x4 x = __builtin_amdgcn_ds_read_tr16_b64_v4i16((LAS s16x4*)(T + off_b((unsigned)r0 + qq, 2u * (unsigned)c + (pp >> 1)) + 8u * (pp & 1u)));
+    const s16x4 y = __builtin_amdgcn_ds_read_tr16_b64_v4i16((LAS s16x4*)(T + off_b((unsigned)r1 + qq, 2u * (unsigned)c + (pp >> 1)) + 8u * (pp & 1u)));
+    return (bf16x8){x[0], x[1], x[2], x[3], y[0], y[1], y[2], y[3]};
+}
 __device__ __forceinline__ int ret_slot(int seq, int h, int dir, int ch) { return seq < 32 ? (((seq * 8 + h) * 2 + dir) * 2 + ch) : (1024 + ((((seq - 32) * 8 + h) * 2 + dir) * 16 + ch)); }
-__device__ __forceinline__ void ret_chain(const Params& p, LAS unsigned char* lds, int seq, int h, int dir, int eh) {
+
+__device__ __forceinline__ void ret_chain(const Params& p, LAS unsigned char* lds, int seq, int h, int dir) {
     const int tid = threadIdx.x, lane = tid & 63, w = tid >> 6, q = lane >> 4, fr = lane & 15;
-    LAS unsigned char* Kt = lds;
-    LAS unsigned char* Vt = lds + 34816;
     const bool smp = seq >= 32; const int nch = smp ? 16 : 2; const int rb = smp ? NPR + (seq - 32) * 2048 : seq * 256;
     const bf16_t* Pk = (const bf16_t*)(p.ws + WS_P) + 3 * SLICE_ELEMS; const bf16_t* Pv = (const bf16_t*)(p.ws + WS_P) + 4 * SLICE_ELEMS;
     bf16_t* Sbuf = (bf16_t*)(p.ws + WS_H);
-    const float* ropeC = (const float*)(p.ws + WS_ROPE); const float* ropeS = ropeC + 2048 * 64;
     const float lg2 = -log1pf(expf(-p.ret_decay[dir * 8 + h])) * LOG2E;
     const float cd = exp2f(lg2 * 128.0f);
-    f32x4 acc[4];
+    f32x4 acc[8];
     if (smp) { const float* S0 = p.state_ret + (size_t)(((seq - 32) * 2 + dir) * 8 + h) * 16384;
 #pragma unroll
-        for (int nb = 0; nb < 4; ++nb)
-#pragma unroll
-            for (int r = 0; r < 4; ++r) acc[nb][r] = S0[(16 * w + 4 * q + r) * 128 + 64 * eh + 16 * nb + fr]; }
+        for (int nb = 0; nb < 8; ++nb)
+#pragma unroll
+            for (int r = 0; r < 4; ++r) { const int dp = 16 * w + 4 * q + r, d = ((dp & 1) << 6) | (dp >> 1); acc[nb][r] = S0[d * 128 + 16 * nb + fr]; } }
     else {
 #pragma unroll
-        for (int nb = 0; nb < 4; ++nb) acc[nb] = (f32x4){0.f, 0.f, 0.f, 0.f}; }
+        for (int nb = 0; nb < 8; ++nb) acc[nb] = (f32x4){0.f, 0.f, 0.f, 0.f}; }
+    u32x4 kreg[4], vreg[4];
+#define RET_ISSUE(chunk) do { _Pragma("unroll") for (int rep = 0; rep < 4; ++rep) { const int it = tid + 512 * rep, chk = it & 15, row = it >> 4; const size_t go = (size_t)(rb + (chunk) * 128 + row) * 1024 + h * 128 + chk * 8; \
+        kreg[rep] = *(const u32x4*)(Pk + go); vreg[rep] = *(const u32x4*)(Pv + go); } } while (0)
+    RET_ISSUE(dir ? nch - 1 : 0);
     for (int step = 0; step < nch; ++step) {
         const int ch = dir ? nch - 1 - step : step;
         { bf16_t* Sd = Sbuf + (size_t)ret_slot(seq, h, dir, ch) * 16384;
 #pragma unroll
-          for (int nb = 0; nb < 4; ++nb) { u32x2 v; v.x = pk2(acc[nb][0], acc[nb][1]); v.y = pk2(acc[nb][2], acc[nb][3]);
-              *(u32x2*)(Sd + (64 * eh + 16 * nb + fr) * 128 + 16 * w + 4 * q) = v; } }
-        { const int tp = tid & 63, fg = tid >> 6, f0 = fg * 8; float o1[2][8], o2[2][8];
-#pragma unroll
-          for (int tk = 0; tk < 2; ++tk) { const int tl = 2 * tp + tk; const size_t row = (size_t)(rb + ch * 128 + tl);
-              const u32x4 a = *(const u32x4*)(Pk + row * 1024 + h * 128 + f0), b = *(const u32x4*)(Pk + row * 1024 + h * 128 + 64 + f0);
-              const float x1[8] = {bflo(a.x), bfhi(a.x), bflo(a.y), bfhi(a.y), bflo(a.z), bfhi(a.z), bflo(a.w), bfhi(a.w)};
-              const float x2[8] = {bflo(b.x), bfhi(b.x), bflo(b.y), bfhi(b.y), bflo(b.z), bfhi(b.z), bflo(b.w), bfhi(b.w)};
-              const float dec = exp2f(lg2 * (float)(dir ? tl : 127 - tl)) * 0.08838834764831845f;
-              if (smp) { const int t = ch * 128 + tl; const f32x4 c0 = *(const f32x4*)(ropeC + t * 64 + f0), c1 = *(const f32x4*)(ropeC + t * 64 + f0 + 4), s0 = *(const f32x4*)(ropeS + t * 64 + f0), s1 = *(const f32x4*)(ropeS + t * 64 + f0 + 4);
-#pragma unroll
-                  for (int j = 0; j < 8; ++j) { const float cs = j < 4 ? c0[j & 3] : c1[j & 3], sn = j < 4 ? s0[j & 3] : s1[j & 3]; o1[tk][j] = (x1[j] * cs - x2[j] * sn) * dec; o2[tk][j] = (x1[j] * sn + x2[j] * cs) * dec; } }
-              else {
-#pragma unroll
-                  for (int j = 0; j < 8; ++j) { o1[tk][j] = x1[j] * dec; o2[tk][j] = x2[j] * dec; } } }
-#pragma unroll
-          for (int j = 0; j < 8; ++j) { *(LAS unsigned*)(Kt + (f0 + j) * 272 + tp * 4) = pk2(o1[0][j], o1[1][j]); *(LAS unsigned*)(Kt + (64 + f0 + j) * 272 + tp * 4) = pk2(o2[0][j], o2[1][j]); }
-          const size_t row0 = (size_t)(rb + ch * 128 + 2 * tp);
-          const u32x4 va = *(const u32x4*)(Pv + row0 * 1024 + h * 128 + 64 * eh + f0), vb = *(const u32x4*)(Pv + (row0 + 1) * 1024 + h * 128 + 64 * eh + f0);
-          const unsigned wa[4] = {va.x, va.y, va.z, va.w}, wb[4] = {vb.x, vb.y, vb.z, vb.w};
-#pragma unroll
-          for (int j = 0; j < 4; ++j) { *(LAS unsigned*)(Vt + (f0 + 2 * j) * 272 + tp * 4) = (wa[j] & 0xffffu) | (wb[j] << 16); *(LAS unsigned*)(Vt + (f0 + 2 * j + 1) * 272 + tp * 4) = (wa[j] >> 16) | (wb[j] & 0xffff0000u); } }
+          for (int nb = 0; nb < 8; ++nb) { u32x2 v; v.x = pk2(acc[nb][0], acc[nb][1]); v.y = pk2(acc[nb][2], acc[nb][3]); *(u32x2*)(Sd + (16 * nb + fr) * 128 + 16 * w + 4 * q) = v; } }
+        LAS unsigned char* Kb = lds + (step & 1) * 65536; LAS unsigned char* Vb = Kb + 32768;
+#pragma unroll
+        for (int rep = 0; rep < 4; ++rep) { const int it = tid + 512 * rep, chk = it & 15, row = it >> 4;
+            const float dec = exp2f(lg2 * (float)(dir ? row : 127 - row)); const u32x4 a = kreg[rep]; u32x4 o;
+            o.x = pk2(bflo(a.x) * dec, bfhi(a.x) * dec); o.y = pk2(bflo(a.y) * dec, bfhi(a.y) * dec); o.z = pk2(bflo(a.z) * dec, bfhi(a.z) * dec); o.w = pk2(bflo(a.w) * dec, bfhi(a.w) * dec);
+            *(LAS u32x4*)(Kb + off_b(row, chk)) = o; *(LAS u32x4*)(Vb + off_b(row, chk)) = vreg[rep]; }
         __syncthreads();
-#pragma unroll
-        for (int nb = 0; nb < 4; ++nb) acc[nb] = acc[nb] * cd;
-#pragma unroll
-        for (int ks = 0; ks < 4; ++ks) { const bf16x8 A = *(const LAS bf16x8*)(Kt + (16 * w + fr) * 272 + (32 * ks + 8 * q) * 2);
-#pragma unroll
-            for (int nb = 0; nb < 4; ++nb) { const bf16x8 B = *(const LAS bf16x8*)(Vt + (16 * nb + fr) * 272 + (32 * ks + 8 * q) * 2); acc[nb] = __builtin_amdgcn_mfma_f32_16x16x32_bf16(A, B, acc[nb], 0, 0, 0); } }
-        __syncthreads();
-    }
+        if (step + 1 < nch) RET_ISSUE(dir ? nch - 2 - step : step + 1);
+#pragma unroll
+        for (int nb = 0; nb < 8; ++nb) acc[nb] = acc[nb] * cd;
+#pragma unroll 1
+        for (int ks = 0; ks < 4; ++ks) { const bf16x8 A = tr_frag(Kb, 32 * ks + 8 * q, 32 * ks + 8 * q + 4, w, lane);
+#pragma unroll
+            for (int nb = 0; nb < 8; ++nb) { const bf16x8 B = tr_frag(Vb, 32 * ks + 8 * q, 32 * ks + 8 * q + 4, nb, lane); acc[nb] = __builtin_amdgcn_mfma_f32_16x16x32_bf16(A, B, acc[nb], 0, 0, 0); } }
+    }
+#undef RET_ISSUE
     if (!smp) { float* So = p.out + OUT_SRET + (size_t)((seq * 2 + dir) * 8 + h) * 16384;
 #pragma unroll
-        for (int nb = 0; nb < 4; ++nb)
-#pragma unroll
-            for (int r = 0; r < 4; ++r) So[(16 * w + 4 * q + r) * 128 + 64 * eh + 16 * nb + fr] = acc[nb][r]; }
-}
-
-__device__ __forceinline__ void ret_out_unit(const Params& p, LAS unsigned char* lds, int gch, int h) {
+        for (int nb = 0; nb < 8; ++nb)
+#pragma unroll
+            for (int r = 0; r < 4; ++r) { const int dp = 16 * w + 4 * q + r, d = ((dp & 1) << 6) | (dp >> 1); So[d * 128 + 16 * nb + fr] = acc[nb][r]; } }
+    __syncthreads();
+}
+
+__device__ __forceinline__ void ret_out_unit(const Params& p, LAS unsigned char* lds, int gch, int h, bf16_t* dry) {
     const int tid = threadIdx.x, lane = tid & 63, w = tid >> 6, q = lane >> 4, fr = lane & 15;
-    LAS unsigned char* Qs = lds; LAS unsigned char* Ks = lds + 34816; LAS unsigned char* Vt = lds + 2 * 34816; LAS unsigned char* Pw = lds + 3 * 34816 + w * 4352;
+    LAS unsigned char* R0 = lds; LAS unsigned char* R1 = lds + 32768; LAS unsigned char* R2 = lds + 65536;
     const bool smp = gch >= 64; const int seq = smp ? 32 + ((gch - 64) >> 4) : (gch >> 1); const int ch = smp ? ((gch - 64) & 15) : (gch & 1);
     const size_t row0 = (size_t)gch * 128;
     const bf16_t* Pq = (const bf16_t*)(p.ws + WS_P) + 2 * SLICE_ELEMS; const bf16_t* Pk = Pq + SLICE_ELEMS; const bf16_t* Pv = Pk + SLICE_ELEMS; bf16_t* Pg = (bf16_t*)(p.ws + WS_P) + 5 * SLICE_ELEMS;
-    const bf16_t* Sbuf = (const bf16_t*)(p.ws + WS_H);
-    const float* ropeC = (const float*)(p.ws + WS_ROPE); const float* ropeS = ropeC + 2048 * 64;
+    const bf16_t* Sf = (const bf16_t*)(p.ws + WS_H) + (size_t)ret_slot(seq, h, 0, ch) * 16384; const bf16_t* Sb = (const bf16_t*)(p.ws + WS_H) + (size_t)ret_slot(seq, h, 1, ch) * 16384;
     const float lgf = -log1pf(expf(-p.ret_decay[h])) * LOG2E, lgb = -log1pf(expf(-p.ret_decay[8 + h])) * LOG2E;
-#pragma unroll
-    for (int rep = 0; rep < 2; ++rep) { const int it = tid + 512 * rep, fg = it & 7, tl = it >> 3, f0 = fg * 8; const size_t row = row0 + tl;
-#pragma unroll
-        for (int which = 0; which < 2; ++which) { const bf16_t* src = which ? Pk : Pq; LAS unsigned char* dst = which ? Ks : Qs; const float scl = which ? 0.08838834764831845f : 1.0f;
-            const u32x4 a = *(const u32x4*)(src + row * 1024 + h * 128 + f0), b = *(const u32x4*)(src + row * 1024 + h * 128 + 64 + f0);
-            const float x1[8] = {bflo(a.x), bfhi(a.x), bflo(a.y), bfhi(a.y), bflo(a.z), bfhi(a.z), bflo(a.w), bfhi(a.w)};
-            const float x2[8] = {bflo(b.x), bfhi(b.x), bflo(b.y), bfhi(b.y), bflo(b.z), bfhi(b.z), bflo(b.w), bfhi(b.w)};
-            float o1[8], o2[8];
-            if (smp) { const int t = ch * 128 + tl; const f32x4 c0 = *(const f32x4*)(ropeC + t * 64 + f0), c1 = *(const f32x4*)(ropeC + t * 64 + f0 + 4), s0 = *(const f32x4*)(ropeS + t * 64 + f0), s1 = *(const f32x4*)(ropeS + t * 64 + f0 + 4);
-#pragma unroll
-                for (int j = 0; j < 8; ++j) { const float cs = j < 4 ? c0[j & 3] : c1[j & 3], sn = j < 4 ? s0[j & 3] : s1[j & 3]; o1[j] = (x1[j] * cs - x2[j] * sn) * scl; o2[j] = (x1[j] * sn + x2[j] * cs) * scl; } }
-            else {
-#pragma unroll
-                for (int j = 0; j < 8; ++j) { o1[j] = x1[j] * scl; o2[j] = x2[j] * scl; } }
-            u32x4 w1, w2; w1.x = pk2(o1[0], o1[1]); w1.y = pk2(o1[2], o1[3]); w1.z = pk2(o1[4], o1[5]); w1.w = pk2(o1[6], o1[7]);
-            w2.x = pk2(o2[0], o2[1]); w2.y = pk2(o2[2], o2[3]); w2.z = pk2(o2[4], o2[5]); w2.w = pk2(o2[6], o2[7]);
-            *(LAS u32x4*)(dst + tl * 272 + f0 * 2) = w1; *(LAS u32x4*)(dst + tl * 272 + (64 + f0) * 2) = w2; } }
-#pragma unroll
-    for (int rep = 0; rep < 2; ++rep) { const int it = tid + 512 * rep, tp = it & 63, eg = it >> 6, e0 = eg * 8; const size_t row = row0 + 2 * tp;
-        const u32x4 va = *(const u32x4*)(Pv + row * 1024 + h * 128 + e0), vb = *(const u32x4*)(Pv + (row + 1) * 1024 + h * 128 + e0);
-        const unsigned wa[4] = {va.x, va.y, va.z, va.w}, wb[4] = {vb.x, vb.y, vb.z, vb.w};
-#pragma unroll
-        for (int j = 0; j < 4; ++j) { *(LAS unsigned*)(Vt + (e0 + 2 * j) * 272 + tp * 4) = (wa[j] & 0xffffu) | (wb[j] << 16); *(LAS unsigned*)(Vt + (e0 + 2 * j + 1) * 272 + tp * 4) = (wa[j] >> 16) | (wb[j] & 0xffff0000u); } }
-    __syncthreads();
-    bf16x8 aQ[4];
-#pragma unroll
-    for (int ks = 0; ks < 4; ++ks) aQ[ks] = *(const LAS bf16x8*)(Qs + (16 * w + fr) * 272 + (32 * ks + 8 * q) * 2);
-#pragma unroll
-    for (int nb = 0; nb < 8; ++nb) { f32x4 s = (f32x4){0.f, 0.f, 0.f, 0.f};
-#pragma unroll
-        for (int ks = 0; ks < 4; ++ks) { const bf16x8 B = *(const LAS bf16x8*)(Ks + (16 * nb + fr) * 272 + (32 * ks + 8 * q) * 2); s = __builtin_amdgcn_mfma_f32_16x16x32_bf16(aQ[ks], B, s, 0, 0, 0); }
-#pragma unroll
-        for (int r = 0; r < 4; ++r) { const int dlt = (16 * w + 4 * q + r) - (16 * nb + fr);
-            const float m = dlt > 0 ? exp2f(lgf * (float)dlt) : (dlt < 0 ? exp2f(lgb * (float)(-dlt)) : 2.0f);
-            *(LAS bf16_t*)(Pw + (4 * q + r) * 272 + (16 * nb + fr) * 2) = f2bf(s[r] * m); } }
-    LDS_FENCE(); __builtin_amdgcn_wave_barrier();
+    LAS unsigned char* R3 = lds + 98304;
+    u32x4 vreg[4];
+#pragma unroll
+    for (int rep = 0; rep < 4; ++rep) { const int it = tid + 512 * rep, chk = it & 15, row = it >> 4; const size_t go = (row0 + row) * 1024 + h * 128 + chk * 8;
+        *(LAS u32x4*)(R0 + off_b(row, chk)) = *(const u32x4*)(Pq + go); *(LAS u32x4*)(R1 + off_b(row, chk)) = *(const u32x4*)(Sf + row * 128 + chk * 8); *(LAS u32x4*)(R2 + off_b(row, chk)) = *(const u32x4*)(Sb + row * 128 + chk * 8);
+        *(LAS u32x4*)(R3 + off_b(row, chk)) = *(const u32x4*)(Pk + go); vreg[rep] = *(const u32x4*)(Pv + go); }
+    __syncthreads();
+    bf16x8 bQ[4];
+#pragma unroll
+    for (int ks = 0; ks < 4; ++ks) bQ[ks] = row_frag(R0, w, ks, lane);
+    const int tl = 16 * w + fr;
+    const float decf = exp2f(lgf * (float)(tl + 1)), decb = exp2f(lgb * (float)(128 - tl));
     f32x4 o[8];
 #pragma unroll
-    for (int eb = 0; eb < 8; ++eb) o[eb] = (f32x4){0.f, 0.f, 0.f, 0.f};
-#pragma unroll
-    for (int ks = 0; ks < 4; ++ks) { const bf16x8 A = *(const LAS bf16x8*)(Pw + fr * 272 + (32 * ks + 8 * q) * 2);
-#pragma unroll
-        for (int eb = 0; eb < 8; ++eb) { const bf16x8 B = *(const LAS bf16x8*)(Vt + (16 * eb + fr) * 272 + (32 * ks + 8 * q) * 2); o[eb] = __builtin_amdgcn_mfma_f32_16x16x32_bf16(A, B, o[eb], 0, 0, 0); } }
-#pragma unroll
-    for (int dir = 0; dir < 2; ++dir) { const bf16_t* Sd = Sbuf + (size_t)ret_slot(seq, h, dir, ch) * 16384; const float lg = dir ? lgb : lgf;
-        float dec[4];
-#pragma unroll
-        for (int r = 0; r < 4; ++r) { const int tl = 16 * w + 4 * q + r; dec[r] = exp2f(lg * (float)(dir ? 128 - tl : tl + 1)); }
-#pragma unroll
-        for (int eb = 0; eb < 8; ++eb) { f32x4 s = (f32x4){0.f, 0.f, 0.f, 0.f};
-#pragma unroll
-            for (int ks = 0; ks < 4; ++ks) { const bf16x8 B = *(const bf16x8*)(Sd + (16 * eb + fr) * 128 + 32 * ks + 8 * q); s = __builtin_amdgcn_mfma_f32_16x16x32_bf16(aQ[ks], B, s, 0, 0, 0); }
-#pragma unroll
-            for (int r = 0; r < 4; ++r) o[eb][r] += dec[r] * s[r]; } }
-    float rstd[4];
-#pragma unroll
-    for (int r = 0; r < 4; ++r) { float ss = 0.f;
-#pragma unroll
-        for (int eb = 0; eb < 8; ++eb) ss += o[eb][r] * o[eb][r];
-        ss += __shfl_xor(ss, 1); ss += __shfl_xor(ss, 2); ss += __shfl_xor(ss, 4); ss += __shfl_xor(ss, 8);
-        rstd[r] = 1.0f / sqrtf(ss * (1.0f / 128.0f) + EPSV); }
-    LDS_FENCE(); __builtin_amdgcn_wave_barrier();
-#pragma unroll
-    for (int eb = 0; eb < 8; ++eb) { const int e = 16 * eb + fr; const float g = p.ret_norm_g[h * 128 + e];
-#pragma unroll
-        for (int r = 0; r < 4; ++r) { const size_t row = row0 + 16 * w + 4 * q + r; const float gt = bflo((unsigned)Pg[row * 1024 + h * 128 + e]);
-            *(LAS bf16_t*)(Pw + (4 * q + r) * 272 + e * 2) = f2bf(o[eb][r] * rstd[r] * g * silu(gt)); } }
-    LDS_FENCE(); __builtin_amdgcn_wave_barrier();
-#pragma unroll
-    for (int it = 0; it < 4; ++it) { const int rr = q + 4 * it; const u32x4 v = *(const LAS u32x4*)(Pw + rr * 272 + fr * 16);
-        *(u32x4*)(Pg + (row0 + 16 * w + rr) * 1024 + h * 128 + fr * 8) = v; }
+    for (int eb = 0; eb < 8; ++eb) { f32x4 s1 = (f32x4){0.f, 0.f, 0.f, 0.f}, s2 = s1;
+#pragma unroll
+        for (int ks = 0; ks < 4; ++ks) { s1 = __builtin_amdgcn_mfma_f32_16x16x32_bf16(row_frag(R1, eb, ks, lane), bQ[ks], s1, 0, 0, 0); s2 = __builtin_amdgcn_mfma_f32_16x16x32_bf16(row_frag(R2, eb, ks, lane), bQ[ks], s2, 0, 0, 0); }
+        o[eb] = s1 * decf + s2 * decb; __builtin_amdgcn_sched_barrier(0); }
+    __syncthreads();
+#pragma unroll
+    for (int rep = 0; rep < 4; ++rep) { const int it = tid + 512 * rep, chk = it & 15, row = it >> 4; *(LAS u32x4*)(R2 + off_b(row, chk)) = vreg[rep]; }
+    __syncthreads();
+    bf16x8 pB[4];
+#pragma unroll
+    for (int k2 = 0; k2 < 4; ++k2) { f32x4 sa = (f32x4){0.f, 0.f, 0.f, 0.f}, sb = sa;
+#pragma unroll
+        for (int ks = 0; ks < 4; ++ks) { sa = __builtin_amdgcn_mfma_f32_16x16x32_bf16(row_frag(R3, 2 * k2, ks, lane), bQ[ks], sa, 0, 0, 0); sb = __builtin_amdgcn_mfma_f32_16x16x32_bf16(row_frag(R3, 2 * k2 + 1, ks, lane), bQ[ks], sb, 0, 0, 0); }
+#pragma unroll
+        for (int r = 0; r < 4; ++r) { const int da = tl - (32 * k2 + 4 * q + r), db = da - 16;
+            sa[r] *= da > 0 ? exp2f(lgf * (float)da) : (da < 0 ? exp2f(lgb * (float)(-da)) : 2.0f);
+            sb[r] *= db > 0 ? exp2f(lgf * (float)db) : (db < 0 ? exp2f(lgb * (float)(-db)) : 2.0f); }
+        u32x4 pk; pk.x = pk2(sa[0], sa[1]); pk.y = pk2(sa[2], sa[3]); pk.z = pk2(sb[0], sb[1]); pk.w = pk2(sb[2], sb[3]);
+        pB[k2] = __builtin_bit_cast(bf16x8, pk); __builtin_amdgcn_sched_barrier(0); }
+#pragma unroll
+    for (int eb = 0; eb < 8; ++eb) {
+#pragma unroll
+        for (int k2 = 0; k2 < 4; ++k2) { const bf16x8 aV = tr_frag(R2, 32 * k2 + 4 * q, 32 * k2 + 16 + 4 * q, eb, lane); o[eb] = __builtin_amdgcn_mfma_f32_16x16x32_bf16(aV, pB[k2], o[eb], 0, 0, 0); }
+        if (eb & 1) __builtin_amdgcn_sched_barrier(0); }
+    float ss = 0.f;
+#pragma unroll
+    for (int eb = 0; eb < 8; ++eb) ss += (o[eb][0] * o[eb][0] + o[eb][1] * o[eb][1]) + (o[eb][2] * o[eb][2] + o[eb][3] * o[eb][3]);
+    ss += __shfl_xor(ss, 16); ss += __shfl_xor(ss, 32);
+    const float rstd = 1.0f / sqrtf(ss * (1.0f / 128.0f) + EPSV);
+#pragma unroll
+    for (int eb = 0; eb < 8; ++eb) { const int col = h * 128 + 16 * eb + 4 * q; const size_t off = (row0 + tl) * 1024 + col;
+        const f32x4 g = *(const f32x4*)(p.ret_norm_g + col); const u32x2 gt = *(const u32x2*)(Pg + off);
+        u32x2 y; y.x = pk2(o[eb][0] * rstd * g[0] * silu(bflo(gt.x)), o[eb][1] * rstd * g[1] * silu(bfhi(gt.x))); y.y = pk2(o[eb][2] * rstd * g[2] * silu(bflo(gt.y)), o[eb][3] * rstd * g[3] * silu(bfhi(gt.y)));
+        *(u32x2*)((dry ? dry : Pg) + off) = y; }
     __syncthreads();
 }
 
@@ -541,6 +542,12 @@
     LAS unsigned char* Ot = lds + 33792 + 17408;
     const bf16_t* xa = (const bf16_t*)(p.ws + WS_P);
     const int T = gt < 128 ? 256 : 2048, t0 = gt < 128 ? (gt & 3) * 64 : ((gt - 128) & 31) * 64; const size_t row0 = (size_t)gt * 64;
+    bf16x8 bW[4][4];
+    { const bf16_t* Wg = (const bf16_t*)(p.ws + WS_WG) + (size_t)h * 512 * 128;
+#pragma unroll
+      for (int g = 0; g < 4; ++g)
+#pragma unroll
+          for (int ks = 0; ks < 4; ++ks) bW[g][ks] = *(const bf16x8*)(Wg + (size_t)(g * 128 + 16 * w + fr) * 128 + 32 * ks + 8 * q); }
     { const int c2 = tid & 63, tg = tid >> 6, hc = h * 128 + 2 * c2;
       const f32x2 w0 = *(const f32x2*)(p.lru_conv_w + hc), w1 = *(const f32x2*)(p.lru_conv_w + 1024 + hc), w2 = *(const f32x2*)(p.lru_conv_w + 2048 + hc), w3 = *(const f32x2*)(p.lru_conv_w + 3072 + hc), bb = *(const f32x2*)(p.lru_conv_b + hc);
       float x0[11], x1[11];
@@ -557,15 +564,12 @@
       for (int mb = 0; mb < 4; ++mb)
 #pragma unroll
           for (int ks = 0; ks < 4; ++ks) aU[mb][ks] = *(const LAS bf16x8*)(Ub + (16 * mb + fr) * 272 + (32 * ks + 8 * q) * 2);
-      const bf16_t* Wg = (const bf16_t*)(p.ws + WS_WG) + (size_t)h * 512 * 128;
-#pragma unroll
-      for (int g = 0; g < 4; ++g) { bf16x8 bW[4];
-#pragma unroll
-          for (int ks = 0; ks < 4; ++ks) bW[ks] = *(const bf16x8*)(Wg + (size_t)(g * 128 + 16 * w + fr) * 128 + 32 * ks + 8 * q);
+#pragma unroll
+      for (int g = 0; g < 4; ++g) {
 #pragma unroll
           for (int mb = 0; mb < 4; ++mb) { f32x4 s = (f32x4){0.f, 0.f, 0.f, 0.f};
 #pragma unroll
-              for (int ks = 0; ks < 4; ++ks) s = __builtin_amdgcn_mfma_f32_16x16x32_bf16(aU[mb][ks], bW[ks], s, 0, 0, 0);
+              for (int ks = 0; ks < 4; ++ks) s = __builtin_amdgcn_mfma_f32_16x16x32_bf16(aU[mb][ks], bW[g][ks], s, 0, 0, 0);
               ga[g][mb][0] = s[0]; ga[g][mb][1] = s[1]; ga[g][mb][2] = s[2]; ga[g][mb][3] = s[3]; } } }
     const int hc = h * 128 + 16 * w + fr;
     const float kf = -8.0f * LOG2E * log1pf(expf(-p.lru_lambda[hc])), kb = -8.0f * LOG2E * log1pf(expf(-p.lru_lambda[1024 + hc]));
@@ -595,16 +599,22 @@
         *(u32x4*)(L + (size_t)tile * SLICE_ELEMS + (row0 + row) * 1024 + h * 128 + chk * 8) = v; }
     __syncthreads();
 }
-__device__ __forceinline__ void lru_pass2_unit(const Params& p, int gt, int half) {
+__device__ __forceinline__ void lru_pass2_unit(const Params& p, int gt, int half, bf16_t* dry) {
     const int tid = threadIdx.x, c4 = half * 512 + (tid & 127) * 4, rg = tid >> 7;
     const bool prm = gt < 128; const int seq = prm ? (gt >> 2) : 32 + ((gt - 128) >> 5); const int ti = prm ? (gt & 3) : ((gt - 128) & 31); const int nT = prm ? 4 : 32; const int gt0 = gt - ti;
     const float* carr = (const float*)(p.ws + WS_CARR);
     f32x4 hf = (f32x4){0.f, 0.f, 0.f, 0.f}, hb = hf;
     if (!prm) { hf = *(const f32x4*)(p.state_lru + (size_t)((seq - 32) * 2 + 0) * 1024 + c4); hb = *(const f32x4*)(p.state_lru + (size_t)((seq - 32) * 2 + 1) * 1024 + c4); }
-    for (int k = 0; k < ti; ++k) { const float* cp = carr + ((size_t)((gt0 + k) * 2 + 0) * 1024 + c4) * 2; const f32x4 c0 = *(const f32x4*)cp, c1 = *(const f32x4*)(cp + 4);
-        hf[0] = c0[0] * hf[0] + c0[1]; hf[1] = c0[2] * hf[1] + c0[3]; hf[2] = c1[0] * hf[2] + c1[1]; hf[3] = c1[2] * hf[3] + c1[3]; }
-    for (int k = nT - 1; k > ti; --k) { const float* cp = carr + ((size_t)((gt0 + k) * 2 + 1) * 1024 + c4) * 2; const f32x4 c0 = *(const f32x4*)cp, c1 = *(const f32x4*)(cp + 4);
-        hb[0] = c0[0] * hb[0] + c0[1]; hb[1] = c0[2] * hb[1] + c0[3]; hb[2] = c1[0] * hb[2] + c1[1]; hb[3] = c1[2] * hb[3] + c1[3]; }
+    for (int k0 = 0; k0 < ti; k0 += 8) { f32x4 c0[8], c1[8];
+#pragma unroll
+        for (int j = 0; j < 8; ++j) { const int k = (k0 + j < ti) ? k0 + j : ti - 1; const float* cp = carr + ((size_t)((gt0 + k) * 2 + 0) * 1024 + c4) * 2; c0[j] = *(const f32x4*)cp; c1[j] = *(const f32x4*)(cp + 4); }
+#pragma unroll
+        for (int j = 0; j < 8; ++j) if (k0 + j < ti) { hf[0] = c0[j][0] * hf[0] + c0[j][1]; hf[1] = c0[j][2] * hf[1] + c0[j][3]; hf[2] = c1[j][0] * hf[2] + c1[j][1]; hf[3] = c1[j][2] * hf[3] + c1[j][3]; } }
+    for (int k0 = nT - 1; k0 > ti; k0 -= 8) { f32x4 c0[8], c1[8];
+#pragma unroll
+        for (int j = 0; j < 8; ++j) { const int k = (k0 - j > ti) ? k0 - j : ti + 1; const float* cp = carr + ((size_t)((gt0 + k) * 2 + 1) * 1024 + c4) * 2; c0[j] = *(const f32x4*)cp; c1[j] = *(const f32x4*)(cp + 4); }
+#pragma unroll
+        for (int j = 0; j < 8; ++j) if (k0 - j > ti) { hb[0] = c0[j][0] * hb[0] + c0[j][1]; hb[1] = c0[j][2] * hb[1] + c0[j][3]; hb[2] = c1[j][0] * hb[2] + c1[j][1]; hb[3] = c1[j][2] * hb[3] + c1[j][3]; } }
     if (prm && rg == 0) {
         if (ti == nT - 1) { const float* cp = carr + ((size_t)(gt * 2 + 0) * 1024 + c4) * 2; const f32x4 c0 = *(const f32x4*)cp, c1 = *(const f32x4*)(cp + 4);
             *(f32x4*)(p.out + OUT_SLRU + (size_t)(seq * 2 + 0) * 1024 + c4) = (f32x4){c0[0] * hf[0] + c0[1], c0[2] * hf[1] + c0[3], c1[0] * hf[2] + c1[1], c1[2] * hf[3] + c1[3]}; }
@@ -617,7 +627,7 @@
         const u32x2 s = *(const u32x2*)(L + off), af = *(const u32x2*)(L + SLICE_ELEMS + off), ab = *(const u32x2*)(L + 2 * SLICE_ELEMS + off), g = *(const u32x2*)(Pga + off);
         const float y0 = (bflo(s.x) + bflo(af.x) * hf[0] + bflo(ab.x) * hb[0]) * silu(bflo(g.x)), y1 = (bfhi(s.x) + bfhi(af.x) * hf[1] + bfhi(ab.x) * hb[1]) * silu(bfhi(g.x));
         const float y2 = (bflo(s.y) + bflo(af.y) * hf[2] + bflo(ab.y) * hb[2]) * silu(bflo(g.y)), y3 = (bfhi(s.y) + bfhi(af.y) * hf[3] + bfhi(ab.y) * hb[3]) * silu(bfhi(g.y));
-        u32x2 o; o.x = pk2(y0, y1); o.y = pk2(y2, y3); *(u32x2*)(Pga + off) = o; }
+        u32x2 o; o.x = pk2(y0, y1); o.y = pk2(y2, y3); *(u32x2*)((dry ? dry : Pga) + off) = o; }
 }
 
 __device__ __forceinline__ void sconv_unit(const Params& p, int gt, int half) {
@@ -722,7 +732,7 @@
     volatile LAS unsigned* MISC = (volatile LAS unsigned*)(lds + LDS_BYTES - 16);
     if (threadIdx.x < 4) MISC[threadIdx.x] = 0u;
     __syncthreads();
-    const XcdBarrier xbar = xcd_barrier_post((unsigned*)(p.ws + WS_CTL), MISC);
+    const XcdBarrier xbar = xcd_barrier_post((unsigned*)(p.ws + WS_CTL) + p.li * 4096, MISC);
 #define SEAM(k) do { if (IN(k) && IN((k) + 1)) { if ((k) == 0) cg::this_grid().sync(); else xcd_barrier(xbar); } } while (0)
     const char* Hb = (const char*)(p.ws + WS_H);
     bf16_t* Pb = (bf16_t*)(p.ws + WS_P);
@@ -732,19 +742,23 @@
     SEAM(0);
     if (IN(1)) normmod_phase(p, p.x_prompt, p.x_sample - (size_t)NPR * D, 0);
     SEAM(1);
-    if (IN(2)) { pg8::GCfg g{2048, 2048, 32, 1 << 30, 0l}; pg8::SchedInProj S{Hb, (const char*)(p.ws + WS_WIN), G, bid}; pg8::EpiBf16Store E{Pb, 1024};
+    if (IN(2)) { pg8::GCfg g{2048, 2048, 32, 1 << 30, 0l}; pg8::SchedInProj S{Hb, (const char*)(p.ws + WS_WIN), G, bid}; pg8::EpiInProjL0 E{Pb, (const float*)(p.ws + WS_ROPE), (const float*)(p.ws + WS_ROPE) + 2048 * 64};
         pg8::gemm_phase(lds, g, S, E); }
     SEAM(2);
     if (IN(3)) {
-        for (int ci = bid; ci < 1280; ci += G) {
-            if (ci < 256) { const int eh = ci & 1, dir = (ci >> 1) & 1, h = (ci >> 2) & 7, b = ci >> 5; ret_chain(p, lds, 32 + b, h, dir, eh); }
-            else { const int cj = ci - 256; const int eh = cj & 1, dir = (cj >> 1) & 1, h = (cj >> 2) & 7, b = cj >> 5; ret_chain(p, lds, b, h, dir, eh); } }
-        for (int u = bid; u < 3072; u += G) lru_pass1_unit(p, lds, u >> 3, u & 7);
+        if (!(p.pad & 1)) {
+            if (G == 256) {
+                if (bid < 128) ret_chain(p, lds, 32 + (bid >> 4), (bid >> 1) & 7, bid & 1);
+                else for (int j = 0; j < 4; ++j) { const int cj = (bid - 128) * 4 + j; ret_chain(p, lds, cj >> 4, (cj >> 1) & 7, cj & 1); }
+            } else for (int ci = bid; ci < 640; ci += G) { if (ci < 128) ret_chain(p, lds, 32 + (ci >> 4), (ci >> 1) & 7, ci & 1); else { const int cj = ci - 128; ret_chain(p, lds, cj >> 4, (cj >> 1) & 7, cj & 1); } }
+        }
+        if (!(p.pad & 2)) for (int u = bid; u < 3072; u += G) lru_pass1_unit(p, lds, u >> 3, u & 7);
     }
     SEAM(3);
     if (IN(4)) {
-        for (int u = bid; u < 1536; u += G) ret_out_unit(p, lds, u >> 3, u & 7);
-        for (int u = bid; u < 768; u += G) lru_pass2_unit(p, u >> 1, u & 1);
+        bf16_t* dry = (p.pad & 16) ? (bf16_t*)p.out + 3 * SLICE_ELEMS : nullptr;
+        if (!(p.pad & 4)) for (int u = bid; u < 1536; u += G) ret_out_unit(p, lds, u >> 3, u & 7, dry);
+        if (!(p.pad & 8)) for (int u = bid; u < 768; u += G) lru_pass2_unit(p, u >> 1, u & 1, dry);
     }
     SEAM(4);
     if (IN(5)) { pg8::GCfg g{1024, 2048, 32, 16, (long)(4 * SLICE_ELEMS * 2) - 2048l}; pg8::SchedOutProj S{(const char*)(Pb + SLICE_ELEMS), (const char*)(p.ws + WS_WOUT), G, bid};
@@ -802,9 +816,15 @@
 #if MK_PER_PHASE_LAUNCH
     for (int ph = 0; ph < NPH; ++ph) { p.ph_lo = ph; p.ph_hi = ph + 1; hipLaunchKernelGGL(mk_fwd, dim3(grid), dim3(512), LDS_BYTES, stream, p); }
 #else
-    p.ph_lo = 0; p.ph_hi = NPH;
-    void* args[] = {&p};
-    hipError_t e = hipLaunchCooperativeKernel((const void*)mk_fwd, dim3(grid), dim3(512), args, LDS_BYTES, stream);
-    if (e != hipSuccess) fprintf(stderr, "kernel_launch: cooperative launch failed: %s (grid %d)\n", hipGetErrorString(e), grid);
+    int plo[3] = {0, 0, 0}, phi[3] = {NPH, 0, 0}, pfl[3] = {0, 0, 0}; int nl = 1;
+    if (MK_PROBE >= 100) { nl = 2; phi[0] = MK_PROBE - 100 + 1; plo[1] = MK_PROBE - 100; phi[1] = NPH; }
+    if (MK_PROBE == 31 || MK_PROBE == 32) { nl = 2; phi[0] = 4; plo[1] = 3; phi[1] = NPH; pfl[1] = MK_PROBE == 31 ? 2 : 1; }
+    if (MK_PROBE == 41 || MK_PROBE == 42) { nl = 3; phi[0] = 4; plo[1] = 4; phi[1] = 5; pfl[1] = 16 | (MK_PROBE == 41 ? 8 : 4); plo[2] = 4; phi[2] = NPH; }
+    for (int li = 0; li < nl; ++li) {
+        p.ph_lo = plo[li]; p.ph_hi = phi[li]; p.li = li; p.pad = pfl[li];
+        void* args[] = {&p};
+        hipError_t e = hipLaunchCooperativeKernel((const void*)mk_fwd, dim3(grid), dim3(512), args, LDS_BYTES, stream);
+        if (e != hipSuccess) fprintf(stderr, "kernel_launch: cooperative launch failed: %s (grid %d)\n", hipGetErrorString(e), grid);
+    }
 #endif
 }
```
